# Kernel tuning notes

Hardware: AMD Instinct MI355X
Metric: run time of the kernel (lower is better)

Reference implementation:

```python
"""One inference step of a 2-layer hybrid streaming encoder trunk (chunk-causal, CHUNK=64).

Layer 0: short gated convolution mixer (LFM2 style) + SwiGLU FFN.
Layer 1: chunked band attention with clipped relative-position bias (U2 style) + SwiGLU FFN.
Every sub-layer is sandwich-normalised: x = x + RMSNorm_post(f(RMSNorm_pre(x))).

Inputs:
  x_prompt  (BATCH, SEQ, D_MODEL)        first SEQ frames of BATCH new streams (positions 0..SEQ-1)
  x_sample  (DEC_BATCH, DEC_SEQ, D_MODEL) next DEC_SEQ frames of DEC_BATCH running streams (positions PAST_LEN..)
  state_conv (N_CONV_LAYERS, DEC_BATCH, CONV_WIDTH-1, D_MODEL)  last 2 conv-input rows per stream
  cache_k, cache_v (N_ATTN_LAYERS, DEC_BATCH, min(BAND_PAST, PAST_LEN), N_HEADS, HEAD_DIM)
      K/V rows of the newest frames the chunk band can still read
  followed by all weights.

Output tuple:
  y_prompt            (BATCH, SEQ, D_MODEL)
  y_sample            (DEC_BATCH, DEC_SEQ, D_MODEL)
  new_state_conv_p    (N_CONV_LAYERS, BATCH, CONV_WIDTH-1, D_MODEL)   last 2 conv-input rows of the prompt
  new_state_conv_s    (N_CONV_LAYERS, DEC_BATCH, CONV_WIDTH-1, D_MODEL) updated conv buffer of the sample group
  new_cache_k_p, new_cache_v_p (N_ATTN_LAYERS, BATCH, min(BAND_PAST, SEQ), N_HEADS, HEAD_DIM)
  new_cache_k_s, new_cache_v_s (N_ATTN_LAYERS, DEC_BATCH, DEC_SEQ, N_HEADS, HEAD_DIM)  new K/V rows
"""
import jax, jax.numpy as jnp
from jax import lax

D_MODEL = 1024
BATCH = 32
SEQ = 2048
DEPTH = 2
DEC_BATCH = 32
DEC_SEQ = 32
PAST_LEN = 1024

CHUNK = 64
N_MIXERS = 2
N_CONV_LAYERS = (DEPTH + 1) // 2
N_ATTN_LAYERS = DEPTH // 2
CONV_WIDTH = 3
N_HEADS = 16
HEAD_DIM = D_MODEL // N_HEADS
PAST_CHUNKS = 8
BAND_PAST = PAST_CHUNKS * CHUNK
BAND = BAND_PAST + CHUNK
MAX_REL_DIST = 128
D_FF = ((8 * D_MODEL + 3 * 256 - 1) // (3 * 256)) * 256
NORM_EPS = 1e-6
NEG_INF = -1e30


def rmsnorm(x, g):
    xf = x.astype(jnp.float32)
    inv = lax.rsqrt(jnp.mean(xf * xf, axis=-1, keepdims=True) + NORM_EPS)
    return (xf * inv * g.astype(jnp.float32)).astype(x.dtype)


def swiglu_ffn(h, w_gate_up, w_down):
    g, u = jnp.split(h @ w_gate_up, 2, axis=-1)
    return (jax.nn.silu(g) * u) @ w_down


def short_conv_mixer(h, conv_buf, w_in, conv_w, w_out):
    b_gate, c_gate, xh = jnp.split(h @ w_in, 3, axis=-1)
    u = c_gate * xh
    u_ext = jnp.concatenate([conv_buf, u], axis=1)
    T = u.shape[1]
    y = conv_w[0] * u_ext[:, 0:T]
    for tap in range(1, CONV_WIDTH):
        y = y + conv_w[tap] * u_ext[:, tap:tap + T]
    out = (b_gate * y) @ w_out
    return out, u_ext[:, -(CONV_WIDTH - 1):]


def _qkv(h, w_qkv):
    B, T, _ = h.shape
    q, k, v = jnp.split(h @ w_qkv, 3, axis=-1)
    shp = (B, T, N_HEADS, HEAD_DIM)
    return q.reshape(shp), k.reshape(shp), v.reshape(shp)


def _rel_bias(table, q_pos, k_pos):
    rel = jnp.clip(q_pos[:, None] - k_pos[None, :], -MAX_REL_DIST, MAX_REL_DIST) + MAX_REL_DIST
    return table[:, rel].astype(jnp.float32)


def _attend(q, k, v, bias, valid):
    s = jnp.einsum('bqhd,bkhd->bhqk', q, k).astype(jnp.float32) * (HEAD_DIM ** -0.5) + bias
    s = jnp.where(valid, s, NEG_INF)
    p = jax.nn.softmax(s, axis=-1)
    return jnp.einsum('bhqk,bkhd->bqhd', p.astype(v.dtype), v)


def chunk_attention_prompt(h, w_qkv, w_o, table):
    B, S, _ = h.shape
    nc = S // CHUNK
    q, k, v = _qkv(h, w_qkv)
    q_chunks = q.reshape(B, nc, CHUNK, N_HEADS, HEAD_DIM)
    pad = ((0, 0), (BAND_PAST, 0), (0, 0), (0, 0))
    k_pad = jnp.pad(k, pad)
    v_pad = jnp.pad(v, pad)
    band_pos = jnp.arange(BAND)
    bias = _rel_bias(table, jnp.arange(CHUNK) + BAND_PAST, band_pos)

    def one_chunk(c):
        q_c = lax.dynamic_index_in_dim(q_chunks, c, axis=1, keepdims=False)
        k_c = lax.dynamic_slice_in_dim(k_pad, c * CHUNK, BAND, axis=1)
        v_c = lax.dynamic_slice_in_dim(v_pad, c * CHUNK, BAND, axis=1)
        valid = (c * CHUNK - BAND_PAST + band_pos) >= 0
        return _attend(q_c, k_c, v_c, bias, valid)

    o = lax.map(one_chunk, jnp.arange(nc))
    o = jnp.moveaxis(o, 0, 1).reshape(B, S, D_MODEL)
    rows = min(BAND_PAST, S)
    return o @ w_o, k[:, S - rows:], v[:, S - rows:]


def chunk_attention_sample(h, cache_k, cache_v, w_qkv, w_o, table):
    B, T, _ = h.shape
    R = cache_k.shape[1]
    q, k, v = _qkv(h, w_qkv)
    k_all = jnp.concatenate([cache_k, k], axis=1)
    v_all = jnp.concatenate([cache_v, v], axis=1)
    bias = _rel_bias(table, R + jnp.arange(T), jnp.arange(R + T))
    o = _attend(q, k_all, v_all, bias, True).reshape(B, T, D_MODEL)
    return o @ w_o, k, v


def setup_inputs(seed: int = 0) -> dict:
    key = jax.random.key(seed)
    ks = jax.random.split(key, 20)
    f32 = jnp.float32

    def nrm(k, shape, scale):
        return jax.random.normal(k, shape, f32) * scale

    kv_rows = min(BAND_PAST, PAST_LEN)
    d_inv = D_MODEL ** -0.5
    return {
        'x_prompt': nrm(ks[0], (BATCH, SEQ, D_MODEL), 1.0),
        'x_sample': nrm(ks[1], (DEC_BATCH, DEC_SEQ, D_MODEL), 1.0),
        'state_conv': nrm(ks[2], (N_CONV_LAYERS, DEC_BATCH, CONV_WIDTH - 1, D_MODEL), 1.0),
        'cache_k': nrm(ks[3], (N_ATTN_LAYERS, DEC_BATCH, kv_rows, N_HEADS, HEAD_DIM), 1.0),
        'cache_v': nrm(ks[4], (N_ATTN_LAYERS, DEC_BATCH, kv_rows, N_HEADS, HEAD_DIM), 1.0),
        'conv_w_in': nrm(ks[5], (N_CONV_LAYERS, D_MODEL, 3 * D_MODEL), d_inv),
        'conv_kernel': nrm(ks[6], (N_CONV_LAYERS, CONV_WIDTH, D_MODEL), CONV_WIDTH ** -0.5),
        'conv_w_out': nrm(ks[7], (N_CONV_LAYERS, D_MODEL, D_MODEL), d_inv),
        'attn_w_qkv': nrm(ks[8], (N_ATTN_LAYERS, D_MODEL, 3 * D_MODEL), d_inv),
        'attn_w_o': nrm(ks[9], (N_ATTN_LAYERS, D_MODEL, D_MODEL), d_inv),
        'attn_rel_bias': nrm(ks[10], (N_ATTN_LAYERS, N_HEADS, 2 * MAX_REL_DIST + 1), 0.5),
        'norm_mix_pre': 1.0 + nrm(ks[11], (DEPTH, D_MODEL), 0.05),
        'norm_mix_post': 1.0 + nrm(ks[12], (DEPTH, D_MODEL), 0.05),
        'norm_ffn_pre': 1.0 + nrm(ks[13], (DEPTH, D_MODEL), 0.05),
        'norm_ffn_post': 1.0 + nrm(ks[14], (DEPTH, D_MODEL), 0.05),
        'ffn_w_gate_up': nrm(ks[15], (DEPTH, D_MODEL, 2 * D_FF), d_inv),
        'ffn_w_down': nrm(ks[16], (DEPTH, D_FF, D_MODEL), D_FF ** -0.5),
    }


def reference(x_prompt, x_sample, state_conv, cache_k, cache_v, conv_w_in, conv_kernel, conv_w_out,
              attn_w_qkv, attn_w_o, attn_rel_bias, norm_mix_pre, norm_mix_post, norm_ffn_pre,
              norm_ffn_post, ffn_w_gate_up, ffn_w_down):
    xp, xs = x_prompt, x_sample
    conv_p, conv_s, kp_l, vp_l, ks_l, vs_l = [], [], [], [], [], []
    for i in range(DEPTH):
        j = i // N_MIXERS
        hp = rmsnorm(xp, norm_mix_pre[i])
        hs = rmsnorm(xs, norm_mix_pre[i])
        if i % N_MIXERS == 0:
            zero_buf = jnp.zeros((xp.shape[0], CONV_WIDTH - 1, D_MODEL), xp.dtype)
            mp, bp = short_conv_mixer(hp, zero_buf, conv_w_in[j], conv_kernel[j], conv_w_out[j])
            ms, bs = short_conv_mixer(hs, state_conv[j], conv_w_in[j], conv_kernel[j], conv_w_out[j])
            conv_p.append(bp)
            conv_s.append(bs)
        else:
            mp, kp, vp = chunk_attention_prompt(hp, attn_w_qkv[j], attn_w_o[j], attn_rel_bias[j])
            ms, kn, vn = chunk_attention_sample(hs, cache_k[j], cache_v[j], attn_w_qkv[j], attn_w_o[j],
                                                attn_rel_bias[j])
            kp_l.append(kp)
            vp_l.append(vp)
            ks_l.append(kn)
            vs_l.append(vn)
        xp = xp + rmsnorm(mp, norm_mix_post[i])
        xs = xs + rmsnorm(ms, norm_mix_post[i])
        fp = swiglu_ffn(rmsnorm(xp, norm_ffn_pre[i]), ffn_w_gate_up[i], ffn_w_down[i])
        fs = swiglu_ffn(rmsnorm(xs, norm_ffn_pre[i]), ffn_w_gate_up[i], ffn_w_down[i])
        xp = xp + rmsnorm(fp, norm_ffn_post[i])
        xs = xs + rmsnorm(fs, norm_ffn_post[i])
    return (xp, xs, jnp.stack(conv_p), jnp.stack(conv_s), jnp.stack(kp_l), jnp.stack(vp_l),
            jnp.stack(ks_l), jnp.stack(vs_l))
```

## Files before the change

### kernel.hip

```cpp
#include <hip/hip_runtime.h>
#include <hip/hip_cooperative_groups.h>
#include <cstdio>
#include <cstdint>
namespace cg = cooperative_groups;
namespace pg8 {
#define PG8_LAS __attribute__((address_space(3)))
typedef unsigned short bf16_t;
typedef short bf16x8 __attribute__((ext_vector_type(8)));
typedef float f32x4 __attribute__((ext_vector_type(4)));
typedef unsigned u32x4 __attribute__((ext_vector_type(4)));
constexpr int BM = 256, BK = 64, HALF = 128, HTB = HALF * BK * 2  , STAGE_BYTES = 8 * HTB, NXCD = 8, WGM = 8;

__host__ __device__ __forceinline__ int lds_byte(int r, int c) { const int st = (r >> 4) * 2 + (c >> 5), rr = r & 15, cc = c & 31, ob = rr * 64 + cc * 2; return st * 1024 + (ob ^ (((ob >> 9) & 1) << 5)); }
__host__ __device__ __forceinline__ void stage_rc(int b, int& R, int& C) { const int st = b / 1024, sb = b % 1024, swz = sb ^ (((sb >> 9) & 1) << 5); R = (st >> 1) * 16 + swz / 64; C = (st & 1) * 32 + (swz % 64) / 2; }
__host__ __device__ __forceinline__ int perm32(int rho) { const int n = rho >> 4, i = rho & 15; return 8 * (i >> 2) + 4 * n + (i & 3); }

struct Unit { int pm, pn; };
struct Gemm { const bf16_t* A; const bf16_t* Bt; int M, N, K; };

struct StaticOrder {
    int nM, nN, nwg, G, c;
    __host__ __device__ void init(int M, int N, int G_, int c_) { nM = M / BM; nN = N / BM; nwg = nM * nN; G = G_; c = c_; }
    __host__ __device__ bool next(int i, Unit& u) const {
        const long L = (long)i * G + c; if (L >= nwg) return false;
        int wgid = (int)L; { const int q = nwg / NXCD, r = nwg % NXCD, xcd = wgid % NXCD, off = wgid / NXCD; wgid = (xcd < r ? xcd * (q + 1) : r * (q + 1) + (xcd - r) * q) + off; }
        const int nig = WGM * nN, gid = wgid / nig, fm = gid * WGM, gsz = (nM - fm) < WGM ? (nM - fm) : WGM;
        u.pm = fm + ((wgid % nig) % gsz); u.pn = (wgid % nig) / gsz; return true;
    }
    __device__ __forceinline__ void a_ready(const Unit&) const {}
    __device__ __forceinline__ void done(const Unit&) const {}
};

__device__ __forceinline__ unsigned cvt_pk_bf16(float lo, float hi) { unsigned r; asm volatile("v_cvt_pk_bf16_f32 %0, %1, %2" : "=v"(r) : "v"(lo), "v"(hi)); return r; }
typedef float f32x2 __attribute__((ext_vector_type(2)));
__device__ __forceinline__ f32x2 gelu_pk(f32x2 v) {
    const f32x2 av = __builtin_elementwise_abs(v), d = av * 0.2316418882f + 1.0f;
    f32x2 t; t.x = __builtin_amdgcn_rcpf(d.x); t.y = __builtin_amdgcn_rcpf(d.y);
    f32x2 q = t * 0.5307027145f + (-0.7265760135f); q = q * t + 0.7107068705f; q = q * t + (-0.142248368f); q = q * t + 0.127414796f; q = q * t;
    const f32x2 s = (v * v) * (-0.72134752044f);
    f32x2 e; e.x = __builtin_amdgcn_exp2f(s.x); e.y = __builtin_amdgcn_exp2f(s.y);
    const f32x2 m = v * (q * e), r = v - m;
    f32x2 o; o.x = v.x < 0.f ? m.x : r.x; o.y = v.y < 0.f ? m.y : r.y; return o;
}

template <int ACT  > struct EpiBf16 {
    static constexpr bool PERM = true, AFTER_DRAIN = false; static_assert(ACT == 0 || ACT == 1, "EpiBf16: ACT is 0 (none) or 1 (gelu_pk)");
    bf16_t* O; int ldc; const float* bias; int split_cols; size_t split_stride; float scale0;
    __device__ __forceinline__ void operator()(const f32x4 (&acc)[2][2][4][2], const Unit& u, int wr, int wc, int fr, int fq) const {
        const int row0 = u.pm * BM + wr * 64 + fr; int colt = u.pn * BM; bf16_t* base = O;
        float sc = 1.f; if (split_cols) { const int t = colt / split_cols; base += (size_t)t * split_stride; colt -= t * split_cols; if (t == 0) sc = scale0; }
        const int col0 = colt + wc * 32 + 8 * fq, bcol0 = u.pn * BM + wc * 32 + 8 * fq;
        f32x4 bv[2][2];
#pragma unroll
        for (int bj = 0; bj < 2; ++bj)
#pragma unroll
            for (int n = 0; n < 2; ++n) bv[bj][n] = bias ? *(const f32x4*)(bias + bcol0 + bj * HALF + 4 * n) : (f32x4){0.f, 0.f, 0.f, 0.f};
#pragma unroll
        for (int ai = 0; ai < 2; ++ai)
#pragma unroll
            for (int m = 0; m < 4; ++m) { bf16_t* rowp = base + (size_t)(row0 + ai * HALF + m * 16) * ldc + col0;
#pragma unroll
                for (int bj = 0; bj < 2; ++bj) { f32x4 v0 = acc[ai][bj][m][0] + bv[bj][0], v1 = acc[ai][bj][m][1] + bv[bj][1];
                    if (ACT == 1) { f32x2 a = gelu_pk((f32x2){v0[0], v0[1]}), b = gelu_pk((f32x2){v0[2], v0[3]}), c = gelu_pk((f32x2){v1[0], v1[1]}), d = gelu_pk((f32x2){v1[2], v1[3]});
                        v0 = (f32x4){a.x, a.y, b.x, b.y}; v1 = (f32x4){c.x, c.y, d.x, d.y}; }
                    v0 = v0 * sc; v1 = v1 * sc; u32x4 w; w.x = cvt_pk_bf16(v0[0], v0[1]); w.y = cvt_pk_bf16(v0[2], v0[3]); w.z = cvt_pk_bf16(v1[0], v1[1]); w.w = cvt_pk_bf16(v1[2], v1[3]);
                    *(u32x4*)(rowp + bj * HALF) = w; } }
    }
};
template <class Epi, class Sched, bool ALIGN_EPI = false, bool SP2 = false>
__device__ __forceinline__ void gemm_phase(PG8_LAS unsigned char* lds, const Gemm g, const Sched& S, const Epi& E) {
    int tid_ = threadIdx.x; asm volatile("" : "+v"(tid_)); const int tid = tid_, wid = __builtin_amdgcn_readfirstlane(tid >> 6), lane = tid & 63, wr = wid >> 2, wc = wid & 3, fr = lane & 15, fq = lane >> 4;
    const int K = g.K, nt = K / BK;
    unsigned voffA[2], voffB[2];
#pragma unroll
    for (int i = 0; i < 2; ++i) { int R, C; stage_rc(tid * 16 + i * 8192, R, C); const int Rb = Epi::PERM ? ((R & ~31) + perm32(R & 31)) : R;
        voffA[i] = (unsigned)(R * K + C) * 2u; voffB[i] = (unsigned)(Rb * K + C) * 2u; }
    const size_t kstep = (size_t)(BK * 2);
    const size_t hstep = (size_t)HALF * K * 2;
    const size_t tstep = 2 * hstep;
    const unsigned ldsw = (unsigned)wid * 1024u;
    const int aoff = lds_byte(wr * 64 + fr, fq * 8), boff = lds_byte(wc * 32 + fr, fq * 8);
#define PG8_SA(b, h) (((b) * 2 + (h)) * HTB)
#define PG8_SB(b, h) ((4 + (b) * 2 + (h)) * HTB)
#define PG8_STAGE(bufoff, gbase, voff) do { _Pragma("unroll") for (int _i = 0; _i < 2; ++_i) \
        __builtin_amdgcn_global_load_lds((const unsigned*)((const char*)(gbase) + (voff)[_i]), (PG8_LAS unsigned*)(lds + (bufoff) + ldsw + _i * 8192), 16, 0, 0); } while (0)
#define PG8_LDA(dst, b, h) do { _Pragma("unroll") for (int m = 0; m < 4; ++m) _Pragma("unroll") for (int k = 0; k < 2; ++k) dst[m][k] = *(const PG8_LAS bf16x8*)(lds + PG8_SA(b, h) + aoff + m * 2048 + k * 1024); } while (0)
#define PG8_LDB(dst, b, h) do { _Pragma("unroll") for (int n = 0; n < 2; ++n) _Pragma("unroll") for (int k = 0; k < 2; ++k) dst[n][k] = *(const PG8_LAS bf16x8*)(lds + PG8_SB(b, h) + boff + n * 2048 + k * 1024); } while (0)
#define PG8_MMA(ai, bj, At, Bt) do { __builtin_amdgcn_s_setprio(1); _Pragma("unroll") for (int m = 0; m < 4; ++m) _Pragma("unroll") for (int n = 0; n < 2; ++n) _Pragma("unroll") for (int k = 0; k < 2; ++k) \
        acc[ai][bj][m][n] = __builtin_amdgcn_mfma_f32_16x16x32_bf16(Bt[n][k], At[m][k], acc[ai][bj][m][n], 0, 0, 0); __builtin_amdgcn_s_setprio(0); } while (0)
#define PG8_WAIT_V(n) asm volatile("s_waitcnt vmcnt(" #n ")" ::: "memory")
#define PG8_WAIT_L(n) asm volatile("s_waitcnt lgkmcnt(" #n ")" ::: "memory")
#define PG8_BAR __builtin_amdgcn_s_barrier()
#define PG8_SCHED __builtin_amdgcn_sched_barrier(0)
    Unit cur, nxt; int ui = 0;
    if (!S.next(0, cur)) return;
    f32x4 acc[2][2][4][2];
#pragma unroll
    for (int a = 0; a < 2; ++a)
#pragma unroll
        for (int b = 0; b < 2; ++b)
#pragma unroll
            for (int m = 0; m < 4; ++m)
#pragma unroll
                for (int n = 0; n < 2; ++n) acc[a][b][m][n] = (f32x4){0.f, 0.f, 0.f, 0.f};
    bf16x8 At[4][2], B0[2][2], B1[2][2];
    const char* cA = (const char*)g.A + (size_t)cur.pm * tstep; const char* cB = (const char*)g.Bt + (size_t)cur.pn * tstep;
    S.a_ready(cur);
    if constexpr (SP2) {
        PG8_STAGE(PG8_SB(0, 0), cB, voffB); PG8_STAGE(PG8_SB(0, 1), cB + hstep, voffB); PG8_STAGE(PG8_SA(0, 0), cA, voffA); PG8_STAGE(PG8_SA(0, 1), cA + hstep, voffA);
        if (wr == 1) PG8_BAR;
        PG8_WAIT_V(2); PG8_BAR;
        PG8_STAGE(PG8_SB(1, 0), cB + kstep, voffB); PG8_STAGE(PG8_SA(1, 0), cA + kstep, voffA); PG8_STAGE(PG8_SB(1, 1), cB + hstep + kstep, voffB);
        PG8_WAIT_V(6); PG8_BAR;
    } else {
        PG8_STAGE(PG8_SB(0, 0), cB, voffB); PG8_STAGE(PG8_SA(0, 0), cA, voffA); PG8_STAGE(PG8_SB(0, 1), cB + hstep, voffB); PG8_STAGE(PG8_SA(0, 1), cA + hstep, voffA);
        if (wr == 1) PG8_BAR;
        PG8_WAIT_V(4); PG8_BAR;
        PG8_STAGE(PG8_SB(1, 0), cB + kstep, voffB); PG8_STAGE(PG8_SA(1, 0), cA + kstep, voffA); PG8_STAGE(PG8_SB(1, 1), cB + hstep + kstep, voffB);
        PG8_WAIT_V(6); PG8_BAR;
    }
    for (;;) {
        const bool has_next = S.next(ui + 1, nxt);
        const char* nA = has_next ? (const char*)g.A + (size_t)nxt.pm * tstep : cA; const char* nB = has_next ? (const char*)g.Bt + (size_t)nxt.pn * tstep : cB;
        for (int t = 0; t < nt; t += 2) {
            const bool last = (t == nt - 2);
            const char* a1 = cA + (size_t)(t + 1) * kstep;
            const char* a2 = last ? nA : cA + (size_t)(t + 2) * kstep; const char* b2 = last ? nB : cB + (size_t)(t + 2) * kstep;
            const char* a3 = a2 + kstep; const char* b3 = b2 + kstep;
            if (last && has_next) S.a_ready(nxt);
            if constexpr (SP2) {
            PG8_LDB(B0, 0, 0); PG8_LDB(B1, 0, 1); PG8_SCHED; PG8_LDA(At, 0, 0); PG8_STAGE(PG8_SA(1, 1), a1 + hstep, voffA);
            PG8_WAIT_V(8); PG8_WAIT_L(0); PG8_BAR; PG8_MMA(0, 0, At, B0); PG8_MMA(0, 1, At, B1); PG8_BAR; PG8_SCHED;
            PG8_LDA(At, 0, 1); PG8_STAGE(PG8_SB(0, 0), b2, voffB); PG8_STAGE(PG8_SB(0, 1), b2 + hstep, voffB); PG8_STAGE(PG8_SA(0, 0), a2, voffA);
            PG8_WAIT_V(8); PG8_WAIT_L(0); PG8_BAR; PG8_MMA(1, 0, At, B0); PG8_MMA(1, 1, At, B1); PG8_BAR; PG8_SCHED;
            PG8_LDB(B0, 1, 0); PG8_LDB(B1, 1, 1); PG8_SCHED; PG8_LDA(At, 1, 0); PG8_STAGE(PG8_SA(0, 1), a2 + hstep, voffA);
            PG8_WAIT_V(8); PG8_WAIT_L(0); PG8_BAR; PG8_MMA(0, 0, At, B0); PG8_MMA(0, 1, At, B1); PG8_BAR; PG8_SCHED;
            PG8_LDA(At, 1, 1); PG8_STAGE(PG8_SB(1, 0), b3, voffB); PG8_STAGE(PG8_SB(1, 1), b3 + hstep, voffB); PG8_STAGE(PG8_SA(1, 0), a3, voffA);
            PG8_WAIT_V(8); PG8_WAIT_L(0); PG8_BAR; PG8_MMA(1, 0, At, B0); PG8_MMA(1, 1, At, B1); PG8_BAR; PG8_SCHED;
            } else {
            PG8_LDB(B0, 0, 0); PG8_SCHED; PG8_LDA(At, 0, 0); PG8_STAGE(PG8_SA(1, 1), a1 + hstep, voffA);
            PG8_WAIT_L(8); PG8_BAR; PG8_WAIT_L(0); PG8_MMA(0, 0, At, B0); PG8_BAR; PG8_SCHED;
            PG8_LDB(B1, 0, 1); PG8_STAGE(PG8_SB(0, 0), b2, voffB);
            PG8_BAR; PG8_WAIT_L(0); PG8_MMA(0, 1, At, B1); PG8_BAR;
            PG8_LDA(At, 0, 1); PG8_STAGE(PG8_SA(0, 0), a2, voffA);
            PG8_BAR; PG8_WAIT_L(0); PG8_MMA(1, 0, At, B0); PG8_BAR; PG8_SCHED;
            PG8_STAGE(PG8_SB(0, 1), b2 + hstep, voffB);
            PG8_WAIT_V(6); PG8_BAR; PG8_MMA(1, 1, At, B1); PG8_BAR;
            PG8_LDB(B0, 1, 0); PG8_SCHED; PG8_LDA(At, 1, 0); PG8_STAGE(PG8_SA(0, 1), a2 + hstep, voffA);
            PG8_WAIT_L(8); PG8_BAR; PG8_WAIT_L(0); PG8_MMA(0, 0, At, B0); PG8_BAR; PG8_SCHED;
            PG8_LDB(B1, 1, 1); PG8_STAGE(PG8_SB(1, 0), b3, voffB);
            PG8_BAR; PG8_WAIT_L(0); PG8_MMA(0, 1, At, B1); PG8_BAR;
            PG8_LDA(At, 1, 1); PG8_STAGE(PG8_SA(1, 0), a3, voffA);
            PG8_BAR; PG8_WAIT_L(0); PG8_MMA(1, 0, At, B0); PG8_BAR; PG8_SCHED;
            PG8_STAGE(PG8_SB(1, 1), b3 + hstep, voffB);
            PG8_WAIT_V(6); PG8_BAR; PG8_MMA(1, 1, At, B1); PG8_BAR;
            }
        }
        if constexpr (ALIGN_EPI) { if (wr == 0) PG8_BAR; }
        if constexpr (!Epi::AFTER_DRAIN) { E(acc, cur, wr, wc, fr, fq); S.done(cur); }
        if (!has_next) break;
#pragma unroll
        for (int a = 0; a < 2; ++a)
#pragma unroll
            for (int b = 0; b < 2; ++b)
#pragma unroll
                for (int m = 0; m < 4; ++m)
#pragma unroll
                    for (int n = 0; n < 2; ++n) acc[a][b][m][n] = (f32x4){0.f, 0.f, 0.f, 0.f};
        cur = nxt; cA = nA; cB = nB; ++ui;
        if constexpr (ALIGN_EPI) { if (wr == 1) PG8_BAR; }
    }
    PG8_WAIT_V(0);
    if constexpr (!ALIGN_EPI) { if (wr == 0) PG8_BAR; }
    PG8_BAR;
    if constexpr (Epi::AFTER_DRAIN) { E.fused(acc, cur, wr, wc, fr, fq, lds, wid, lane); S.done(cur); }
#undef PG8_SA
#undef PG8_SB
#undef PG8_STAGE
#undef PG8_LDA
#undef PG8_LDB
#undef PG8_MMA
#undef PG8_WAIT_V
#undef PG8_WAIT_L
#undef PG8_BAR
#undef PG8_SCHED
}
}

#define LAS __attribute__((address_space(3)))
typedef unsigned short bf16_t;
typedef unsigned u32x4 __attribute__((ext_vector_type(4)));
typedef unsigned u32x2 __attribute__((ext_vector_type(2)));
typedef float f32x4 __attribute__((ext_vector_type(4)));
typedef float f32x16 __attribute__((ext_vector_type(16)));
typedef short bf16x8 __attribute__((ext_vector_type(8)));
typedef short s16x4 __attribute__((ext_vector_type(4)));

constexpr int D = 1024, NB = 32, SEQ = 2048, DB = 32, DS = 32, NH = 16, HD = 64, DFF = 2816;
constexpr int MP = NB * SEQ;
constexpr int MS = DB * DS;
constexpr int M = MP + MS;
constexpr int CROWS = 512;
constexpr float EPS = 1e-6f;
constexpr float LOG2E = 1.4426950408889634f;
constexpr float QSCALE = 0.125f * LOG2E;
constexpr int NWAVES = 8;
#ifndef REP_KVOUT
#define REP_KVOUT 1
#endif
#ifndef REP_SAMPLE
#define REP_SAMPLE 1
#endif
#ifndef REP_PROMPT
#define REP_PROMPT 1
#endif

constexpr size_t O_Y = 0;
constexpr size_t O_CONVP = (size_t)M * D;
constexpr size_t O_CONVS = O_CONVP + 65536;
constexpr size_t O_KP = O_CONVS + 65536;
constexpr size_t O_VP = O_KP + (size_t)NB * CROWS * D;
constexpr size_t O_KS = O_VP + (size_t)NB * CROWS * D;
constexpr size_t O_VS = O_KS + (size_t)MS * D;
constexpr size_t O_END = O_VS + (size_t)MS * D;

constexpr size_t MiB = 1u << 20;
constexpr size_t WS_WIN = 0, WS_WOUT = 6 * MiB, WS_WGU0 = 8 * MiB, WS_WGU1 = 19 * MiB, WS_WD0 = 30 * MiB, WS_WD1 = 30 * MiB + 5632 * 1024,
                 WS_WQKV = 41 * MiB, WS_WO = 47 * MiB, WS_KC = 50 * MiB, WS_VC = 82 * MiB, WS_CTL = 120 * MiB;
constexpr size_t WS_XN = 128 * MiB, WS_A = 258 * MiB, WS_B = 388 * MiB, WS_C = 518 * MiB, WS_MO = 648 * MiB, WS_O = 128 * MiB  , WS_XR = 778 * MiB, WS_END = 908 * MiB;

constexpr int LDS_BYTES = 131072 + 8192, MISC_OFF = 131072 + 4096, CW_BAR = 4096  , CTL_BYTES = 65536;

__device__ __forceinline__ float bf2f(unsigned short b) { return __uint_as_float(((unsigned)b) << 16); }
__device__ __forceinline__ float bflo(unsigned w) { return __uint_as_float(w << 16); }
__device__ __forceinline__ float bfhi(unsigned w) { return __uint_as_float(w & 0xffff0000u); }
__device__ __forceinline__ unsigned pk2(float lo, float hi) { return pg8::cvt_pk_bf16(lo, hi); }
__device__ __forceinline__ float wave_sum(float v) {
#pragma unroll
    for (int o = 1; o < 64; o <<= 1) v += __shfl_xor(v, o);
    return v;
}

namespace pg8 {
struct EpiConvIn {
    static constexpr bool PERM = true, AFTER_DRAIN = false;
    bf16_t* Bg; bf16_t* U;
    __device__ __forceinline__ void operator()(const f32x4 (&acc)[2][2][4][2], const Unit& u, int wr, int wc, int fr, int fq) const {
        const int row0 = u.pm * BM + wr * 64 + fr;
        if (u.pn < 4) {
            const int col0 = u.pn * BM + wc * 32 + 8 * fq;
#pragma unroll
            for (int ai = 0; ai < 2; ++ai)
#pragma unroll
                for (int m = 0; m < 4; ++m) { bf16_t* rowp = Bg + (size_t)(row0 + ai * HALF + m * 16) * 1024 + col0;
#pragma unroll
                    for (int bj = 0; bj < 2; ++bj) { const f32x4 v0 = acc[ai][bj][m][0], v1 = acc[ai][bj][m][1];
                        u32x4 w; w.x = cvt_pk_bf16(v0[0], v0[1]); w.y = cvt_pk_bf16(v0[2], v0[3]); w.z = cvt_pk_bf16(v1[0], v1[1]); w.w = cvt_pk_bf16(v1[2], v1[3]);
                        *(u32x4*)(rowp + bj * HALF) = w; } }
        } else {
            const int col0 = (u.pn - 4) * HALF + wc * 32 + 8 * fq;
#pragma unroll
            for (int ai = 0; ai < 2; ++ai)
#pragma unroll
                for (int m = 0; m < 4; ++m) { bf16_t* rowp = U + (size_t)(row0 + ai * HALF + m * 16) * 1024 + col0;
                    const f32x4 v0 = acc[ai][0][m][0] * acc[ai][1][m][0], v1 = acc[ai][0][m][1] * acc[ai][1][m][1];
                    u32x4 w; w.x = cvt_pk_bf16(v0[0], v0[1]); w.y = cvt_pk_bf16(v0[2], v0[3]); w.z = cvt_pk_bf16(v1[0], v1[1]); w.w = cvt_pk_bf16(v1[2], v1[3]);
                    *(u32x4*)(rowp) = w; }
        }
    }
};
struct EpiSwiGLU {
    static constexpr bool PERM = true, AFTER_DRAIN = false;
    bf16_t* H;
    __device__ __forceinline__ float act(float g, float uu) const { return g * uu * __builtin_amdgcn_rcpf(1.0f + __builtin_amdgcn_exp2f(-1.4426950408889634f * g)); }
    __device__ __forceinline__ void operator()(const f32x4 (&acc)[2][2][4][2], const Unit& u, int wr, int wc, int fr, int fq) const {
        const int row0 = u.pm * BM + wr * 64 + fr;
        const int col0 = u.pn * HALF + wc * 32 + 8 * fq;
#pragma unroll
        for (int ai = 0; ai < 2; ++ai)
#pragma unroll
            for (int m = 0; m < 4; ++m) { bf16_t* rowp = H + (size_t)(row0 + ai * HALF + m * 16) * 2816 + col0;
                const f32x4 g0 = acc[ai][0][m][0], g1 = acc[ai][0][m][1], u0 = acc[ai][1][m][0], u1 = acc[ai][1][m][1];
                u32x4 w; w.x = cvt_pk_bf16(act(g0[0], u0[0]), act(g0[1], u0[1])); w.y = cvt_pk_bf16(act(g0[2], u0[2]), act(g0[3], u0[3]));
                w.z = cvt_pk_bf16(act(g1[0], u1[0]), act(g1[1], u1[1])); w.w = cvt_pk_bf16(act(g1[2], u1[2]), act(g1[3], u1[3]));
                *(u32x4*)(rowp) = w; }
    }
};
}

struct Args {
    const float *x_prompt, *x_sample, *state_conv, *cache_k, *cache_v, *conv_w_in, *conv_kernel, *conv_w_out, *attn_w_qkv, *attn_w_o, *attn_rel_bias,
        *norm_mix_pre, *norm_mix_post, *norm_ffn_pre, *norm_ffn_post, *ffn_w_gate_up, *ffn_w_down;
    float* out; unsigned char* ws;
};

template <int MODE> __device__ __forceinline__ int dest_row(int n) {
    if (MODE == 1) { const int hh = n / DFF, rem = n - hh * DFF; return ((rem >> 7) << 8) + (hh << 7) + (rem & 127); }
    if (MODE == 2) { if (n < 1024) return n; const int np = n - 1024, hh = np >> 10, rem = np & 1023; return 1024 + ((rem >> 7) << 8) + (hh << 7) + (rem & 127); }
    return n;
}
template <int MODE> __device__ __forceinline__ void transpose_item(const float* W, int K, int N, bf16_t* WT, LAS float* scr, int item, int lane) {
    const int nblk = N / 32, kb = item / nblk, nb = item % nblk, k0 = 64 * kb, n0 = 32 * nb;
#pragma unroll 8
    for (int i = 0; i < 32; ++i) { const int kk = 2 * i + (lane >> 5); scr[kk * 33 + (lane & 31)] = W[(size_t)(k0 + kk) * N + n0 + (lane & 31)]; }
    asm volatile("s_waitcnt lgkmcnt(0)" ::: "memory");
    const int c = lane & 7; const int drow = dest_row<MODE>(n0);
#pragma unroll
    for (int j = 0; j < 4; ++j) { const int n = (lane >> 3) + 8 * j; const LAS float* s = scr + (8 * c) * 33 + n;
        u32x4 o; o.x = pk2(s[0 * 33], s[1 * 33]); o.y = pk2(s[2 * 33], s[3 * 33]); o.z = pk2(s[4 * 33], s[5 * 33]); o.w = pk2(s[6 * 33], s[7 * 33]);
        *(u32x4*)(WT + (size_t)(drow + n) * K + k0 + 8 * c) = o; }
    asm volatile("s_waitcnt lgkmcnt(0)" ::: "memory");
}

__device__ __forceinline__ void norm_row(const float* xrow, const float* g, bf16_t* orow, int lane) {
    const f32x4* xr = (const f32x4*)xrow + lane; const f32x4* gr = (const f32x4*)g + lane;
    f32x4 v[4]; float s = 0.f;
#pragma unroll
    for (int j = 0; j < 4; ++j) { v[j] = xr[64 * j]; s += (v[j].x * v[j].x + v[j].y * v[j].y) + (v[j].z * v[j].z + v[j].w * v[j].w); }
    const float inv = 1.0f / sqrtf(wave_sum(s) * (1.f / D) + EPS);
    u32x2* o8 = (u32x2*)orow + lane;
#pragma unroll
    for (int j = 0; j < 4; ++j) { const f32x4 gg = gr[64 * j]; u32x2 w; w.x = pk2(v[j].x * inv * gg.x, v[j].y * inv * gg.y); w.y = pk2(v[j].z * inv * gg.z, v[j].w * inv * gg.w); o8[64 * j] = w; }
}
template <int XIN, int XOUT> __device__ __forceinline__ void res_pass(const Args& a, const bf16_t* MO, bf16_t* XR, bf16_t* XN, float* Y, const float* gp, const float* gn, int gw, int NGW, int lane) {
    const f32x4* gr = (const f32x4*)gp + lane;
    for (int m0 = gw; m0 < M; m0 += 2 * NGW) {
        int mm[2]; mm[0] = m0; mm[1] = (m0 + NGW < M) ? m0 + NGW : m0;
        f32x4 mv[2][4], xv[2][4]; float s[2] = {0.f, 0.f};
#pragma unroll
        for (int k = 0; k < 2; ++k) {
            const int m = mm[k];
            const u32x2* mr = (const u32x2*)(MO + (size_t)m * D) + lane;
#pragma unroll
            for (int j = 0; j < 4; ++j) { const u32x2 w = mr[64 * j]; mv[k][j] = (f32x4){bflo(w.x), bfhi(w.x), bflo(w.y), bfhi(w.y)}; }
            if (XIN == 0) { const float* xr = m < MP ? a.x_prompt + (size_t)m * D : a.x_sample + (size_t)(m - MP) * D;
#pragma unroll
                for (int j = 0; j < 4; ++j) xv[k][j] = ((const f32x4*)xr + lane)[64 * j];
            } else { const u32x2* xr = (const u32x2*)(XR + (size_t)m * D) + lane;
#pragma unroll
                for (int j = 0; j < 4; ++j) { const u32x2 w = xr[64 * j]; xv[k][j] = (f32x4){bflo(w.x), bfhi(w.x), bflo(w.y), bfhi(w.y)}; } }
        }
#pragma unroll
        for (int k = 0; k < 2; ++k)
#pragma unroll
            for (int j = 0; j < 4; ++j) s[k] += (mv[k][j].x * mv[k][j].x + mv[k][j].y * mv[k][j].y) + (mv[k][j].z * mv[k][j].z + mv[k][j].w * mv[k][j].w);
        float inv[2], s2[2] = {0.f, 0.f};
#pragma unroll
        for (int k = 0; k < 2; ++k) inv[k] = 1.0f / sqrtf(wave_sum(s[k]) * (1.f / D) + EPS);
#pragma unroll
        for (int k = 0; k < 2; ++k)
#pragma unroll
            for (int j = 0; j < 4; ++j) { const f32x4 gg = gr[64 * j]; xv[k][j] = xv[k][j] + mv[k][j] * inv[k] * gg;
                s2[k] += (xv[k][j].x * xv[k][j].x + xv[k][j].y * xv[k][j].y) + (xv[k][j].z * xv[k][j].z + xv[k][j].w * xv[k][j].w); }
        if (XOUT == 1) {
#pragma unroll
            for (int k = 0; k < 2; ++k) { f32x4* xo = (f32x4*)(Y + (size_t)mm[k] * D) + lane;
#pragma unroll
                for (int j = 0; j < 4; ++j) xo[64 * j] = xv[k][j]; }
        } else {
            const f32x4* g2 = (const f32x4*)gn + lane;
#pragma unroll
            for (int k = 0; k < 2; ++k) {
                const float inv2 = 1.0f / sqrtf(wave_sum(s2[k]) * (1.f / D) + EPS);
                u32x2* xo = (u32x2*)(XR + (size_t)mm[k] * D) + lane; u32x2* o8 = (u32x2*)(XN + (size_t)mm[k] * D) + lane;
#pragma unroll
                for (int j = 0; j < 4; ++j) { const f32x4 gg = g2[64 * j]; const f32x4 x = xv[k][j];
                    u32x2 wx; wx.x = pk2(x.x, x.y); wx.y = pk2(x.z, x.w); xo[64 * j] = wx;
                    u32x2 w; w.x = pk2(x.x * inv2 * gg.x, x.y * inv2 * gg.y); w.y = pk2(x.z * inv2 * gg.z, x.w * inv2 * gg.w); o8[64 * j] = w; }
            }
        }
    }
}

namespace att {
__device__ __forceinline__ int crow(int i, int h) { return (i & 3) + 8 * (i >> 2) + 4 * h; }
typedef short v4i16_t __attribute__((ext_vector_type(4)));
__device__ __forceinline__ s16x4 vtr(const LAS unsigned char* p) { return __builtin_bit_cast(s16x4, __builtin_amdgcn_ds_read_tr16_b64_v4i16((LAS v4i16_t*)p)); }
struct Item { const bf16_t* q; const bf16_t* kc; const bf16_t* vc; const bf16_t* kn; const bf16_t* vn; bf16_t* o; float* kso; float* vso; int nc, kt0, kt1, qpos0, head; };

__device__ __forceinline__ void load_tile(const Item& it, int kt, int lane, bf16x8 (&kf)[4], u32x4 (&vr)[4]) {
    const int r = lane & 31, h = lane >> 5;
    const bf16_t* kp = kt < it.nc ? it.kc + (size_t)kt * 32 * 1024 : it.kn + (size_t)(kt - it.nc) * 32 * 1024;
    const bf16_t* vp = kt < it.nc ? it.vc + (size_t)kt * 32 * 1024 : it.vn + (size_t)(kt - it.nc) * 32 * 1024;
#pragma unroll
    for (int s = 0; s < 4; ++s) kf[s] = *(const bf16x8*)(kp + (size_t)r * 1024 + 16 * s + 8 * h);
#pragma unroll
    for (int i = 0; i < 4; ++i) vr[i] = *(const u32x4*)(vp + (size_t)((lane >> 3) + 8 * i) * 1024 + (lane & 7) * 8);
}

__device__ __forceinline__ void attn_item(const Item& it, LAS unsigned char* vlds, LAS float* tab, const float* table, int lane) {
    const int r = lane & 31, h = lane >> 5;
    asm volatile("s_waitcnt lgkmcnt(0)" ::: "memory");
    for (int i = lane; i < 257; i += 64) tab[i] = table[it.head * 257 + i] * LOG2E;
    bf16x8 qf[4];
#pragma unroll
    for (int s = 0; s < 4; ++s) qf[s] = *(const bf16x8*)(it.q + (size_t)r * 1024 + 16 * s + 8 * h);
    f32x16 o0, o1;
#pragma unroll
    for (int i = 0; i < 16; ++i) { o0[i] = 0.f; o1[i] = 0.f; }
    float mrun = -1e30f, lrun = 0.f;
    asm volatile("s_waitcnt lgkmcnt(0)" ::: "memory");
    const float cfar = tab[256];
    const int qpos = it.qpos0 + r;
    const int i16 = lane & 15, q4 = i16 >> 2, p4 = i16 & 3, g = (lane >> 4) & 1;
    const LAS unsigned char* trbase = vlds + (4 * h + q4) * 128 + (16 * g + 4 * p4) * 2;
    bf16x8 kf[4]; u32x4 vr[4];
    load_tile(it, it.kt0, lane, kf, vr);
    for (int kt = it.kt0; kt < it.kt1; ++kt) {
        bf16x8 kn_[4]; u32x4 vn_[4];
        if (kt + 1 < it.kt1) load_tile(it, kt + 1, lane, kn_, vn_);
        else {
#pragma unroll
            for (int s = 0; s < 4; ++s) { kn_[s] = kf[s]; vn_[s] = vr[s]; }
        }
        asm volatile("s_waitcnt lgkmcnt(0)" ::: "memory");
#pragma unroll
        for (int i = 0; i < 4; ++i) *(LAS u32x4*)(vlds + ((lane >> 3) + 8 * i) * 128 + (lane & 7) * 16) = vr[i];
        f32x16 p;
#pragma unroll
        for (int i = 0; i < 16; ++i) p[i] = 0.f;
#pragma unroll
        for (int s = 0; s < 4; ++s) p = __builtin_amdgcn_mfma_f32_32x32x16_bf16(kf[s], qf[s], p, 0, 0, 0);
        const int kb = 32 * kt;
        if (it.qpos0 - (kb + 31) >= 128) {
#pragma unroll
            for (int i = 0; i < 16; ++i) p[i] += cfar;
        } else {
#pragma unroll
            for (int i = 0; i < 16; ++i) { int dd = qpos - (kb + crow(i, h)); dd = dd < -128 ? -128 : (dd > 128 ? 128 : dd); p[i] += tab[dd + 128]; }
        }
        float tm = p[0];
#pragma unroll
        for (int i = 1; i < 16; ++i) tm = fmaxf(tm, p[i]);
        tm = fmaxf(tm, __shfl_xor(tm, 32));
        const float mnew = fmaxf(mrun, tm);
        const float sc = __builtin_amdgcn_exp2f(mrun - mnew);
        mrun = mnew;
        float ps = 0.f;
#pragma unroll
        for (int i = 0; i < 16; ++i) { p[i] = __builtin_amdgcn_exp2f(p[i] - mnew); ps += p[i]; }
        lrun = lrun * sc + ps;
#pragma unroll
        for (int i = 0; i < 16; ++i) { o0[i] *= sc; o1[i] *= sc; }
        u32x4 w0, w1;
        w0.x = pk2(p[0], p[1]); w0.y = pk2(p[2], p[3]); w0.z = pk2(p[4], p[5]); w0.w = pk2(p[6], p[7]);
        w1.x = pk2(p[8], p[9]); w1.y = pk2(p[10], p[11]); w1.z = pk2(p[12], p[13]); w1.w = pk2(p[14], p[15]);
        const bf16x8 pf0 = __builtin_bit_cast(bf16x8, w0), pf1 = __builtin_bit_cast(bf16x8, w1);
        asm volatile("s_waitcnt lgkmcnt(0)" ::: "memory");
#pragma unroll
        for (int s = 0; s < 2; ++s) {
            const s16x4 a_lo = vtr(trbase + (16 * s) * 128), a_hi = vtr(trbase + (16 * s + 8) * 128);
            const s16x4 b_lo = vtr(trbase + (16 * s) * 128 + 64), b_hi = vtr(trbase + (16 * s + 8) * 128 + 64);
            const bf16x8 va = __builtin_shufflevector(a_lo, a_hi, 0, 1, 2, 3, 4, 5, 6, 7), vb = __builtin_shufflevector(b_lo, b_hi, 0, 1, 2, 3, 4, 5, 6, 7);
            o0 = __builtin_amdgcn_mfma_f32_32x32x16_bf16(va, s == 0 ? pf0 : pf1, o0, 0, 0, 0);
            o1 = __builtin_amdgcn_mfma_f32_32x32x16_bf16(vb, s == 0 ? pf0 : pf1, o1, 0, 0, 0);
        }
#pragma unroll
        for (int s = 0; s < 4; ++s) { kf[s] = kn_[s]; vr[s] = vn_[s]; }
    }
    if (it.kso) {
        load_tile(it, it.nc, lane, kf, vr);
#pragma unroll
        for (int s = 0; s < 4; ++s) { const u32x4 w = __builtin_bit_cast(u32x4, kf[s]); float* d = it.kso + (size_t)r * 1024 + 16 * s + 8 * h;
            *(f32x4*)d = (f32x4){bflo(w.x), bfhi(w.x), bflo(w.y), bfhi(w.y)}; *(f32x4*)(d + 4) = (f32x4){bflo(w.z), bfhi(w.z), bflo(w.w), bfhi(w.w)}; }
#pragma unroll
        for (int i = 0; i < 4; ++i) { const u32x4 w = vr[i]; float* d = it.vso + (size_t)((lane >> 3) + 8 * i) * 1024 + (lane & 7) * 8;
            *(f32x4*)d = (f32x4){bflo(w.x), bfhi(w.x), bflo(w.y), bfhi(w.y)}; *(f32x4*)(d + 4) = (f32x4){bflo(w.z), bfhi(w.z), bflo(w.w), bfhi(w.w)}; }
    }
    lrun += __shfl_xor(lrun, 32);
    const float inv = 1.0f / lrun;
    bf16_t* orow = it.o + (size_t)r * 1024 + 4 * h;
#pragma unroll
    for (int g4 = 0; g4 < 4; ++g4) {
        u32x2 a, b;
        a.x = pk2(o0[4 * g4] * inv, o0[4 * g4 + 1] * inv); a.y = pk2(o0[4 * g4 + 2] * inv, o0[4 * g4 + 3] * inv);
        b.x = pk2(o1[4 * g4] * inv, o1[4 * g4 + 1] * inv); b.y = pk2(o1[4 * g4 + 2] * inv, o1[4 * g4 + 3] * inv);
        *(u32x2*)(orow + 8 * g4) = a; *(u32x2*)(orow + 32 + 8 * g4) = b;
    }
}

constexpr int KROW = 144, KTILE = 64 * KROW, VTILE = 64 * 128, A_K = 0, A_V = 2 * KTILE, A_TAB = A_V + 2 * VTILE, A_SLOT = A_TAB + 1296;
__device__ __forceinline__ float max3f(float a, float b, float c) { float r; asm("v_max3_f32 %0, %1, %2, %3" : "=v"(r) : "v"(a), "v"(b), "v"(c)); return r; }
__device__ __forceinline__ void attn_unit(int b, int hh, int cq, const bf16_t* Qg, const bf16_t* Kg, const bf16_t* Vg, bf16_t* Og, float* kout, float* vout, const float* table, LAS unsigned char* lds, int tid, int lane, int wave) {
    constexpr float THR = 8.0f;
    const int r = lane & 31, h = lane >> 5;
    const int c = 4 * cq + (wave >> 1), half = wave & 1;
    const int j0 = (4 * cq - 8) > 0 ? (4 * cq - 8) : 0, j1 = 4 * cq + 3;
    const size_t rb = (size_t)b * SEQ;
    LAS float* tab = (LAS float*)(lds + A_TAB);
    if (tid < 324) tab[tid] = table[hh * 257 + (tid < 256 ? tid : 256)] * LOG2E;
    const int lrow = tid >> 3, lch = tid & 7;
    const bf16_t* kgp = Kg + (rb + lrow) * D + hh * HD + lch * 8; const bf16_t* vgp = Vg + (rb + lrow) * D + hh * HD + lch * 8;
    const int kwoff = A_K + lrow * KROW + lch * 16, vwoff = A_V + lrow * 128 + ((lch ^ (((lrow >> 1) & 1) << 2)) << 4);
    const long korow = (long)b * CROWS - (SEQ - CROWS) + lrow; float* kop = kout + korow * D + hh * HD + lch * 8; float* vop = vout + korow * D + hh * HD + lch * 8;
#define ATT_KVOUT(tile) do { if (cq >= 6 && (tile) >= 4 * cq) { float* kd = kop + (long)(tile) * 64 * D; float* vd = vop + (long)(tile) * 64 * D; \
        *(f32x4*)kd = (f32x4){bflo(kreg.x), bfhi(kreg.x), bflo(kreg.y), bfhi(kreg.y)}; *(f32x4*)(kd + 4) = (f32x4){bflo(kreg.z), bfhi(kreg.z), bflo(kreg.w), bfhi(kreg.w)}; \
        *(f32x4*)vd = (f32x4){bflo(vreg.x), bfhi(vreg.x), bflo(vreg.y), bfhi(vreg.y)}; *(f32x4*)(vd + 4) = (f32x4){bflo(vreg.z), bfhi(vreg.z), bflo(vreg.w), bfhi(vreg.w)}; } } while (0)
    u32x4 kreg = *(const u32x4*)(kgp + (size_t)j0 * 64 * D), vreg = *(const u32x4*)(vgp + (size_t)j0 * 64 * D);
    bf16x8 qf[4];
    const bf16_t* qp = Qg + (rb + 64 * c + 32 * half + r) * D + hh * HD + 8 * h;
#pragma unroll
    for (int s = 0; s < 4; ++s) qf[s] = *(const bf16x8*)(qp + 16 * s);
    *(LAS u32x4*)(lds + kwoff) = kreg; *(LAS u32x4*)(lds + vwoff) = vreg;
    ATT_KVOUT(j0);
    kreg = *(const u32x4*)(kgp + (size_t)(j0 + 1) * 64 * D); vreg = *(const u32x4*)(vgp + (size_t)(j0 + 1) * 64 * D);
    f32x16 o0, o1;
#pragma unroll
    for (int i = 0; i < 16; ++i) { o0[i] = 0.f; o1[i] = 0.f; }
    float mrun = 0.f, lrun = 0.f;
    const int i16 = lane & 15, q4 = i16 >> 2, p4 = i16 & 3, g = (lane >> 4) & 1;
    const int troff = A_V + (4 * h + q4) * 128 + ((32 * g) ^ (((q4 >> 1) & 1) << 6)) + 8 * p4;
    const int kroff = A_K + r * KROW + 16 * h;
    __syncthreads();
    const float cfar = tab[256];
    f32x16 negf;
#pragma unroll
    for (int i = 0; i < 16; ++i) negf[i] = cfar;
    asm volatile("" : "+v"(negf));
    const int qpos = 64 * c + 32 * half + r;
    bool first = true;
    for (int j = j0; j <= j1; ++j) {
        const int bufk = ((j - j0) & 1) * KTILE, bufv = ((j - j0) & 1) * VTILE;
        if (j < j1) { const int nbk = ((j + 1 - j0) & 1) * KTILE, nbv = ((j + 1 - j0) & 1) * VTILE; *(LAS u32x4*)(lds + nbk + kwoff) = kreg; *(LAS u32x4*)(lds + nbv + vwoff) = vreg; ATT_KVOUT(j + 1); }
        if (j + 2 <= j1) { kreg = *(const u32x4*)(kgp + (size_t)(j + 2) * 64 * D); vreg = *(const u32x4*)(vgp + (size_t)(j + 2) * 64 * D); }
        if (j >= c - 8 && j <= c) {
            f32x16 p0, p1;
            bf16x8 ka[4], kb[4];
#pragma unroll
            for (int s = 0; s < 4; ++s) { ka[s] = *(const LAS bf16x8*)(lds + bufk + kroff + 32 * s); kb[s] = *(const LAS bf16x8*)(lds + bufk + kroff + 32 * KROW + 32 * s); }
            if (j <= c - 3) {
                p0 = __builtin_amdgcn_mfma_f32_32x32x16_bf16(ka[0], qf[0], negf, 0, 0, 0);
                p1 = __builtin_amdgcn_mfma_f32_32x32x16_bf16(kb[0], qf[0], negf, 0, 0, 0);
            } else {
                const LAS float* tb = tab + (qpos - 64 * j - 4 * h + 128 - 59);
#pragma unroll
                for (int i = 0; i < 16; ++i) { p0[i] = tb[59 - ((i & 3) + 8 * (i >> 2))] - mrun; p1[i] = tb[59 - 32 - ((i & 3) + 8 * (i >> 2))] - mrun; }
                p0 = __builtin_amdgcn_mfma_f32_32x32x16_bf16(ka[0], qf[0], p0, 0, 0, 0);
                p1 = __builtin_amdgcn_mfma_f32_32x32x16_bf16(kb[0], qf[0], p1, 0, 0, 0);
            }
#pragma unroll
            for (int s = 1; s < 4; ++s) {
                p0 = __builtin_amdgcn_mfma_f32_32x32x16_bf16(ka[s], qf[s], p0, 0, 0, 0);
                p1 = __builtin_amdgcn_mfma_f32_32x32x16_bf16(kb[s], qf[s], p1, 0, 0, 0);
            }
            float ta = max3f(p0[0], p0[1], p1[0]), tb2 = max3f(p0[2], p0[3], p1[1]);
            ta = max3f(ta, p1[2], p1[3]);
#pragma unroll
            for (int i = 4; i < 16; i += 4) { ta = max3f(ta, p0[i], p0[i + 1]); tb2 = max3f(tb2, p0[i + 2], p0[i + 3]); ta = max3f(ta, p1[i], p1[i + 1]); tb2 = max3f(tb2, p1[i + 2], p1[i + 3]); }
            float tm = fmaxf(ta, tb2);
            { auto rr = __builtin_amdgcn_permlane32_swap(__float_as_uint(tm), __float_as_uint(tm), false, false); tm = fmaxf(__uint_as_float(rr[0]), __uint_as_float(rr[1])); }
            if (first || __any(tm > THR)) {
                const float dl = first ? tm : fmaxf(tm, 0.f); mrun += dl;
                const float sc = __builtin_amdgcn_exp2f(-dl); lrun *= sc;
#pragma unroll
                for (int i = 0; i < 16; ++i) { p0[i] -= dl; p1[i] -= dl; o0[i] *= sc; o1[i] *= sc; negf[i] = cfar - mrun; }
                asm volatile("" : "+v"(negf));
                first = false;
            }
            float ps0 = 0.f, ps1 = 0.f;
#pragma unroll
            for (int i = 0; i < 16; ++i) { p0[i] = __builtin_amdgcn_exp2f(p0[i]); p1[i] = __builtin_amdgcn_exp2f(p1[i]); ps0 += p0[i]; ps1 += p1[i]; }
            lrun += ps0 + ps1;
            u32x4 w0, w1, w2, w3;
            w0.x = pk2(p0[0], p0[1]); w0.y = pk2(p0[2], p0[3]); w0.z = pk2(p0[4], p0[5]); w0.w = pk2(p0[6], p0[7]);
            w1.x = pk2(p0[8], p0[9]); w1.y = pk2(p0[10], p0[11]); w1.z = pk2(p0[12], p0[13]); w1.w = pk2(p0[14], p0[15]);
            w2.x = pk2(p1[0], p1[1]); w2.y = pk2(p1[2], p1[3]); w2.z = pk2(p1[4], p1[5]); w2.w = pk2(p1[6], p1[7]);
            w3.x = pk2(p1[8], p1[9]); w3.y = pk2(p1[10], p1[11]); w3.z = pk2(p1[12], p1[13]); w3.w = pk2(p1[14], p1[15]);
            const bf16x8 pf[4] = {__builtin_bit_cast(bf16x8, w0), __builtin_bit_cast(bf16x8, w1), __builtin_bit_cast(bf16x8, w2), __builtin_bit_cast(bf16x8, w3)};
#pragma unroll
            for (int ks = 0; ks < 4; ++ks) {
                const LAS unsigned char* tb = lds + bufv + troff + ks * 16 * 128;
                const s16x4 a_lo = vtr(tb), a_hi = vtr(tb + 8 * 128);
                const LAS unsigned char* tb1 = lds + bufv + (troff ^ 64) + ks * 16 * 128;
                const s16x4 b_lo = vtr(tb1), b_hi = vtr(tb1 + 8 * 128);
                const bf16x8 va = __builtin_shufflevector(a_lo, a_hi, 0, 1, 2, 3, 4, 5, 6, 7), vb = __builtin_shufflevector(b_lo, b_hi, 0, 1, 2, 3, 4, 5, 6, 7);
                o0 = __builtin_amdgcn_mfma_f32_32x32x16_bf16(va, pf[ks], o0, 0, 0, 0);
                o1 = __builtin_amdgcn_mfma_f32_32x32x16_bf16(vb, pf[ks], o1, 0, 0, 0);
            }
        }
        asm volatile("s_waitcnt lgkmcnt(0)\n\ts_barrier" ::: "memory");
    }
    lrun += __shfl_xor(lrun, 32);
    const float inv = 1.0f / lrun;
    bf16_t* orow = Og + (rb + 64 * c + 32 * half + r) * D + hh * HD + 4 * h;
#pragma unroll
    for (int g4 = 0; g4 < 4; ++g4) {
        u32x2 x, y;
        x.x = pk2(o0[4 * g4] * inv, o0[4 * g4 + 1] * inv); x.y = pk2(o0[4 * g4 + 2] * inv, o0[4 * g4 + 3] * inv);
        y.x = pk2(o1[4 * g4] * inv, o1[4 * g4 + 1] * inv); y.y = pk2(o1[4 * g4 + 2] * inv, o1[4 * g4 + 3] * inv);
        *(u32x2*)(orow + 8 * g4) = x; *(u32x2*)(orow + 32 + 8 * g4) = y;
    }
#undef ATT_KVOUT
}
}

#define XB_TMO      128
#define XB_XCNT(j)  (256  + 64 * (j))
#define XB_XSUB(j)  (1280 + 64 * (j))
#define XB_XGEN(j)  (2304 + 64 * (j))
#define XB_TOP      3328
#define XB_TOPGEN   3392
#define XCD_BAR_WORDS 3456
#define XB_SPIN_CAP (1u << 18)

__device__ __forceinline__ unsigned xb_ld(unsigned* p)              { return __hip_atomic_load(p, __ATOMIC_RELAXED, __HIP_MEMORY_SCOPE_AGENT); }
__device__ __forceinline__ unsigned xb_add(unsigned* p, unsigned v) { return __hip_atomic_fetch_add(p, v, __ATOMIC_RELAXED, __HIP_MEMORY_SCOPE_AGENT); }
__device__ __forceinline__ unsigned xb_xcc_id() { return (unsigned)__builtin_amdgcn_s_getreg((3 << 11) | 20) & 0xFu; }
#define XB_SPIN(cond, bar) do { unsigned _sp = 0; while (cond) { __builtin_amdgcn_s_sleep(1); \
    if ((++_sp & 255u) == 0u) { if (xb_ld(&(bar)[XB_TMO])) break; if (_sp > XB_SPIN_CAP) { atomicAdd(&(bar)[XB_TMO], 1u); break; } } } } while (0)

struct XcdBarrier {
    unsigned* bar; unsigned x;
    volatile LAS unsigned* st;
};

__device__ __forceinline__ XcdBarrier xcd_barrier_post(unsigned* bar, volatile LAS unsigned* st) {
    XcdBarrier b; b.bar = bar; b.x = xb_xcc_id(); b.st = st;
    if (threadIdx.x == 0) (void)xb_add(&bar[XB_XCNT(b.x)], 1u);
    return b;
}
__device__ __forceinline__ void xcd_barrier_complete(unsigned* bar, unsigned x, unsigned& nloc, unsigned& nx) {
    const unsigned G = gridDim.x * gridDim.y * gridDim.z;
    unsigned sum, cnt, mine, sp = 0u;
    for (;;) {
        sum = 0u; cnt = 0u; mine = 0u;
#pragma unroll
        for (unsigned j = 0; j < 16; ++j) { const unsigned c = xb_ld(&bar[XB_XCNT(j)]); sum += c; cnt += (c > 0u) ? 1u : 0u; mine = (j == x) ? c : mine; }
        if (sum == G) break;
        __builtin_amdgcn_s_sleep(1);
        if ((++sp & 255u) == 0u) { if (xb_ld(&bar[XB_TMO])) break; if (sp > XB_SPIN_CAP) { atomicAdd(&bar[XB_TMO], 1u); break; } }
    }
    nloc = mine > 0u ? mine : 1u; nx = cnt > 0u ? cnt : 1u;
}

__device__ __forceinline__ void xcd_barrier(const XcdBarrier& b) {
    asm volatile("s_waitcnt vmcnt(0)" ::: "memory");
    __syncthreads();
    if (threadIdx.x == 0) {
        unsigned* bar = b.bar;
        __builtin_amdgcn_s_waitcnt(0);
        unsigned nloc = b.st[0], nx = b.st[1];
        if (nloc == 0u) { xcd_barrier_complete(bar, b.x, nloc, nx); b.st[0] = nloc; b.st[1] = nx; }
        const unsigned old = xb_add(&bar[XB_XSUB(b.x)], 1u);
        const unsigned gen = old / nloc;
        if (old + 1u == (gen + 1u) * nloc) {
            __builtin_amdgcn_fence(__ATOMIC_RELEASE, "agent");
            asm volatile("s_waitcnt vmcnt(0)" ::: "memory");
            const unsigned og = xb_add(&bar[XB_TOP], 1u);
            const unsigned tg = og / nx;
            if (og + 1u == (tg + 1u) * nx) xb_add(&bar[XB_TOPGEN], 1u);
            else XB_SPIN(xb_ld(&bar[XB_TOPGEN]) == tg, bar);
            __builtin_amdgcn_fence(__ATOMIC_ACQUIRE, "agent");
            xb_add(&bar[XB_XGEN(b.x)], 1u);
            asm volatile("s_waitcnt vmcnt(0)" ::: "memory");
        } else {
            XB_SPIN(xb_ld(&bar[XB_XGEN(b.x)]) == gen, bar);
            __builtin_amdgcn_fence(__ATOMIC_ACQUIRE, "agent");
            asm volatile("s_waitcnt vmcnt(0)" ::: "memory");
        }
    }
    __syncthreads();
}


__global__ void __launch_bounds__(NWAVES * 64, 2) fwd_kernel(Args a) {
    extern __shared__ __attribute__((aligned(16))) unsigned char lds_raw[];
    cg::grid_group grid = cg::this_grid();
    LAS unsigned char* lds = (LAS unsigned char*)lds_raw;
    const int tid = threadIdx.x, lane = tid & 63, wave = __builtin_amdgcn_readfirstlane(tid >> 6);
    const int G = gridDim.x, gw = blockIdx.x * NWAVES + wave, NGW = G * NWAVES;
    unsigned char* ws = a.ws;
    bf16_t* Win_t = (bf16_t*)(ws + WS_WIN); bf16_t* Wout_t = (bf16_t*)(ws + WS_WOUT);
    bf16_t* Wgu_t0 = (bf16_t*)(ws + WS_WGU0); bf16_t* Wgu_t1 = (bf16_t*)(ws + WS_WGU1);
    bf16_t* Wd_t0 = (bf16_t*)(ws + WS_WD0); bf16_t* Wd_t1 = (bf16_t*)(ws + WS_WD1);
    bf16_t* Wqkv_t = (bf16_t*)(ws + WS_WQKV); bf16_t* Wo_t = (bf16_t*)(ws + WS_WO);
    bf16_t* KC = (bf16_t*)(ws + WS_KC); bf16_t* VC = (bf16_t*)(ws + WS_VC);
    bf16_t* XN = (bf16_t*)(ws + WS_XN); bf16_t* BA = (bf16_t*)(ws + WS_A); bf16_t* BB = (bf16_t*)(ws + WS_B); bf16_t* BC = (bf16_t*)(ws + WS_C);
    bf16_t* MO = (bf16_t*)(ws + WS_MO); bf16_t* OB = (bf16_t*)(ws + WS_O); bf16_t* HB = BA; bf16_t* XR = (bf16_t*)(ws + WS_XR);
    float* Y = a.out + O_Y;
    unsigned* qctr = (unsigned*)(ws + WS_CTL);
    { volatile LAS unsigned* st0 = (volatile LAS unsigned*)(lds + MISC_OFF); if (tid < 16) st0[tid] = 0u; }
    __syncthreads();
    XcdBarrier bar = xcd_barrier_post((unsigned*)(ws + WS_CTL) + CW_BAR, (volatile LAS unsigned*)(lds + MISC_OFF) + 8);

    {
        LAS float* scr = (LAS float*)(lds + wave * 16384);
        constexpr int I_IN = 16 * 96, I_OUT = 16 * 32, I_GU = 16 * 176, I_D = 44 * 32;
        constexpr int NITEMS = 2 * I_IN + 2 * I_OUT + 2 * I_GU + 2 * I_D;
        for (int it = gw; it < NITEMS; it += NGW) {
            int r = it;
            if (r < I_IN) { transpose_item<2>(a.conv_w_in, D, 3 * D, Win_t, scr, r, lane); continue; } r -= I_IN;
            if (r < I_OUT) { transpose_item<0>(a.conv_w_out, D, D, Wout_t, scr, r, lane); continue; } r -= I_OUT;
            if (r < I_GU) { transpose_item<1>(a.ffn_w_gate_up, D, 2 * DFF, Wgu_t0, scr, r, lane); continue; } r -= I_GU;
            if (r < I_GU) { transpose_item<1>(a.ffn_w_gate_up + (size_t)D * 2 * DFF, D, 2 * DFF, Wgu_t1, scr, r, lane); continue; } r -= I_GU;
            if (r < I_D) { transpose_item<0>(a.ffn_w_down, DFF, D, Wd_t0, scr, r, lane); continue; } r -= I_D;
            if (r < I_D) { transpose_item<0>(a.ffn_w_down + (size_t)DFF * D, DFF, D, Wd_t1, scr, r, lane); continue; } r -= I_D;
            if (r < I_IN) { transpose_item<0>(a.attn_w_qkv, D, 3 * D, Wqkv_t, scr, r, lane); continue; } r -= I_IN;
            transpose_item<0>(a.attn_w_o, D, D, Wo_t, scr, r, lane);
        }
        {
            const size_t n8 = (size_t)DB * CROWS * D / 8; const size_t gt = (size_t)blockIdx.x * (NWAVES * 64) + tid, NT = (size_t)G * NWAVES * 64;
            for (size_t i = gt; i < 2 * n8; i += NT) {
                const float* src = i < n8 ? a.cache_k + i * 8 : a.cache_v + (i - n8) * 8; bf16_t* dst = i < n8 ? KC + i * 8 : VC + (i - n8) * 8;
                const f32x4 v0 = *(const f32x4*)src, v1 = *(const f32x4*)(src + 4);
                u32x4 w; w.x = pk2(v0.x, v0.y); w.y = pk2(v0.z, v0.w); w.z = pk2(v1.x, v1.y); w.w = pk2(v1.z, v1.w);
                *(u32x4*)dst = w;
            }
        }
        for (int m = gw; m < M; m += NGW) { const float* xr = m < MP ? a.x_prompt + (size_t)m * D : a.x_sample + (size_t)(m - MP) * D; norm_row(xr, a.norm_mix_pre, XN + (size_t)m * D, lane); }
    }
    grid.sync();
    { pg8::Gemm g{XN, Win_t, M, 3 * D, D}; pg8::StaticOrder S; S.init(M, 3 * D, G, (int)blockIdx.x); pg8::EpiConvIn E{BA, BB};
      pg8::gemm_phase<pg8::EpiConvIn, pg8::StaticOrder, true, true>(lds, g, S, E); }
    xcd_barrier(bar);
    {
        const f32x4* wp = (const f32x4*)a.conv_kernel + lane;
        f32x4 w0[4], w1[4], w2[4];
#pragma unroll
        for (int j = 0; j < 4; ++j) { w0[j] = wp[64 * j]; w1[j] = wp[256 + 64 * j]; w2[j] = wp[512 + 64 * j]; }
        for (int blk = gw; blk < M / 4; blk += NGW) {
            const int m0 = blk * 4; const bool samp = m0 >= MP; const int t0 = samp ? ((m0 - MP) & 31) : (m0 & 2047); const int b = samp ? ((m0 - MP) >> 5) : (m0 >> 11); const int T = samp ? DS : SEQ;
            const u32x2* up = (const u32x2*)(BB + (size_t)m0 * D) + lane; const u32x2* bp = (const u32x2*)(BA + (size_t)m0 * D) + lane;
            u32x2 ur[6][4], br[4][4];
#pragma unroll
            for (int k = 2; k < 6; ++k)
#pragma unroll
                for (int j = 0; j < 4; ++j) { ur[k][j] = up[(k - 2) * 256 + 64 * j]; br[k - 2][j] = bp[(k - 2) * 256 + 64 * j]; }
            f32x4 h0[4], h1[4];
            if (t0 > 0) {
#pragma unroll
                for (int j = 0; j < 4; ++j) { const u32x2 a0 = up[64 * j - 512], a1 = up[64 * j - 256];
                    h0[j] = (f32x4){bflo(a0.x), bfhi(a0.x), bflo(a0.y), bfhi(a0.y)}; h1[j] = (f32x4){bflo(a1.x), bfhi(a1.x), bflo(a1.y), bfhi(a1.y)}; }
            } else if (samp) {
                const f32x4* st = (const f32x4*)(a.state_conv + (size_t)b * 2 * D) + lane;
#pragma unroll
                for (int j = 0; j < 4; ++j) { h0[j] = st[64 * j]; h1[j] = st[256 + 64 * j]; }
            } else {
#pragma unroll
                for (int j = 0; j < 4; ++j) { h0[j] = (f32x4){0.f, 0.f, 0.f, 0.f}; h1[j] = h0[j]; }
            }
            u32x2* yo = (u32x2*)(BC + (size_t)m0 * D) + lane;
            float* so = (t0 == T - 4) ? a.out + (samp ? O_CONVS : O_CONVP) + (size_t)b * 2 * D : nullptr;
#pragma unroll
            for (int j = 0; j < 4; ++j) {
                f32x4 u2 = h0[j], u1 = h1[j];
#pragma unroll
                for (int k = 0; k < 4; ++k) {
                    const u32x2 uw = ur[k + 2][j]; const f32x4 u0 = (f32x4){bflo(uw.x), bfhi(uw.x), bflo(uw.y), bfhi(uw.y)};
                    const u32x2 bw = br[k][j]; const f32x4 bg = (f32x4){bflo(bw.x), bfhi(bw.x), bflo(bw.y), bfhi(bw.y)};
                    const f32x4 y = bg * (w0[j] * u2 + w1[j] * u1 + w2[j] * u0);
                    u32x2 o; o.x = pk2(y.x, y.y); o.y = pk2(y.z, y.w); yo[k * 256 + 64 * j] = o;
                    if (so && k >= 2) *((f32x4*)(so + (size_t)(k - 2) * D) + lane + 64 * j) = u0;
                    u2 = u1; u1 = u0;
                }
            }
        }
    }
    xcd_barrier(bar);
    { pg8::Gemm g{BC, Wout_t, M, D, D}; pg8::StaticOrder S; S.init(M, D, G, (int)blockIdx.x); pg8::EpiBf16<0> E{MO, D, nullptr, 0, 0, 1.f};
      pg8::gemm_phase<pg8::EpiBf16<0>, pg8::StaticOrder, true, true>(lds, g, S, E); }
    xcd_barrier(bar);
    res_pass<0, 0>(a, MO, XR, XN, Y, a.norm_mix_post, a.norm_ffn_pre, gw, NGW, lane);
    xcd_barrier(bar);
    { pg8::Gemm g{XN, Wgu_t0, M, 2 * DFF, D}; pg8::StaticOrder S; S.init(M, 2 * DFF, G, (int)blockIdx.x); pg8::EpiSwiGLU E{HB};
      pg8::gemm_phase<pg8::EpiSwiGLU, pg8::StaticOrder, true, true>(lds, g, S, E); }
    xcd_barrier(bar);
    { pg8::Gemm g{HB, Wd_t0, M, D, DFF}; pg8::StaticOrder S; S.init(M, D, G, (int)blockIdx.x); pg8::EpiBf16<0> E{MO, D, nullptr, 0, 0, 1.f};
      pg8::gemm_phase<pg8::EpiBf16<0>, pg8::StaticOrder, true, true>(lds, g, S, E); }
    xcd_barrier(bar);
    res_pass<1, 0>(a, MO, XR, XN, Y, a.norm_ffn_post, a.norm_mix_pre + D, gw, NGW, lane);
    xcd_barrier(bar);
    { pg8::Gemm g{XN, Wqkv_t, M, 3 * D, D}; pg8::StaticOrder S; S.init(M, 3 * D, G, (int)blockIdx.x);
      pg8::EpiBf16<0> E{BA, D, nullptr, D, (size_t)(WS_B - WS_A) / 2, QSCALE};
      pg8::gemm_phase<pg8::EpiBf16<0>, pg8::StaticOrder, true, true>(lds, g, S, E); }
    xcd_barrier(bar);
    {
        constexpr int NGS1 = (DB * NH) / 8, NPU1 = NB * NH * 8, NGS = NGS1 * REP_SAMPLE, NPU = NPU1 * REP_PROMPT;
        LAS unsigned char* vlds = lds + wave * 4096; LAS float* tabw = (LAS float*)(lds + 32768 + wave * 1088);
        volatile LAS int* slot = (volatile LAS int*)(lds + 65536);
        if (tid == 0) *slot = (int)atomicAdd(qctr, 1u);
        __syncthreads();
        int wi = *slot;
        __syncthreads();
        while (wi < NGS + NPU) {
            int nxt = 0;
            if (tid == 0) nxt = (int)atomicAdd(qctr, 1u);
            if (wi < NGS) {
                att::Item it;
                const int si = (wi % NGS1) * 8 + wave, b = si >> 4, hh = si & 15;
                const size_t rb = (size_t)MP + (size_t)b * DS;
                it.q = BA + rb * D + hh * HD; it.o = OB + rb * D + hh * HD;
                it.kc = KC + (size_t)b * CROWS * D + hh * HD; it.vc = VC + (size_t)b * CROWS * D + hh * HD; it.kn = BB + rb * D + hh * HD; it.vn = BC + rb * D + hh * HD; it.nc = CROWS / 32;
                it.kt0 = 0; it.kt1 = CROWS / 32 + 1; it.qpos0 = CROWS; it.head = hh;
                it.kso = (wi < NGS1) ? a.out + O_KS + (size_t)b * DS * D + hh * HD : nullptr; it.vso = a.out + O_VS + (size_t)b * DS * D + hh * HD;
                att::attn_item(it, vlds, tabw, a.attn_rel_bias, lane);
            } else {
                const int u = (wi - NGS) % NPU1, bh = u >> 3, cq = 7 - (u & 7);
                att::attn_unit(bh >> 4, bh & 15, cq, BA, BB, BC, OB, a.out + O_KP, a.out + O_VP, a.attn_rel_bias, lds, tid, lane, wave);
            }
            __syncthreads();
            if (tid == 0) *slot = nxt;
            __syncthreads();
            wi = *slot;
        }
    }
    xcd_barrier(bar);
    { pg8::Gemm g{OB, Wo_t, M, D, D}; pg8::StaticOrder S; S.init(M, D, G, (int)blockIdx.x); pg8::EpiBf16<0> E{MO, D, nullptr, 0, 0, 1.f};
      pg8::gemm_phase<pg8::EpiBf16<0>, pg8::StaticOrder, true, true>(lds, g, S, E); }
    xcd_barrier(bar);
    res_pass<1, 0>(a, MO, XR, XN, Y, a.norm_mix_post + D, a.norm_ffn_pre + D, gw, NGW, lane);
    xcd_barrier(bar);
    { pg8::Gemm g{XN, Wgu_t1, M, 2 * DFF, D}; pg8::StaticOrder S; S.init(M, 2 * DFF, G, (int)blockIdx.x); pg8::EpiSwiGLU E{HB};
      pg8::gemm_phase<pg8::EpiSwiGLU, pg8::StaticOrder, true, true>(lds, g, S, E); }
    xcd_barrier(bar);
    { pg8::Gemm g{HB, Wd_t1, M, D, DFF}; pg8::StaticOrder S; S.init(M, D, G, (int)blockIdx.x); pg8::EpiBf16<0> E{MO, D, nullptr, 0, 0, 1.f};
      pg8::gemm_phase<pg8::EpiBf16<0>, pg8::StaticOrder, true, true>(lds, g, S, E); }
    xcd_barrier(bar);
    res_pass<1, 1>(a, MO, XR, XN, Y, a.norm_ffn_post + D, nullptr, gw, NGW, lane);
}

extern "C" void kernel_launch(void* const* d_in, const int* in_sizes, int n_in, void* d_out, int out_size, void* d_ws, size_t ws_size, hipStream_t stream) {
    static int grid = 0;
    if (grid == 0) {
        if (n_in != 17 || (size_t)out_size != O_END || ws_size < WS_END) { fprintf(stderr, "kernel_launch: unexpected shapes n_in %d out %d ws %zu\n", n_in, out_size, ws_size); grid = -1; return; }
        int dev = 0, cus = 0, per_cu = 0;
        hipGetDevice(&dev); hipDeviceGetAttribute(&cus, hipDeviceAttributeMultiprocessorCount, dev);
        if (hipFuncSetAttribute((const void*)fwd_kernel, hipFuncAttributeMaxDynamicSharedMemorySize, LDS_BYTES) != hipSuccess) { fprintf(stderr, "kernel_launch: hipFuncSetAttribute failed\n"); grid = -1; return; }
        if (hipOccupancyMaxActiveBlocksPerMultiprocessor(&per_cu, (const void*)fwd_kernel, NWAVES * 64, LDS_BYTES) != hipSuccess || per_cu < 1) { fprintf(stderr, "kernel_launch: occupancy query says %d\n", per_cu); per_cu = 1; }
        (void)hipGetLastError();
        grid = cus;
    }
    if (grid < 0) return;
    if (hipMemsetAsync((char*)d_ws + WS_CTL, 0, CTL_BYTES, stream) != hipSuccess) { fprintf(stderr, "kernel_launch: memset failed\n"); return; }
    Args a{};
    const float** p = (const float**)&a;
    for (int i = 0; i < 17; ++i) p[i] = (const float*)d_in[i];
    a.out = (float*)d_out; a.ws = (unsigned char*)d_ws;
    void* args[] = {&a};
    hipError_t e = hipLaunchCooperativeKernel((const void*)fwd_kernel, dim3(grid), dim3(NWAVES * 64), args, LDS_BYTES, stream);
    if (e != hipSuccess) fprintf(stderr, "cooperative launch failed: %s (grid %d)\n", hipGetErrorString(e), grid);
}
```

Baseline: 4.194 ms.

## Split-K the sample-row tail of N=D GEMMs and read fp32 KV cache directly

The N=1024 GEMMs (conv out, FFN down, attention out) now handle prompt rows with the normal tiling. The 1024 sample rows form a tail tile set that is split along K (4 or 11 ways) into fp32 partial buffers, which the residual pass sums before normalising. This spreads the small tail across more workgroups to reduce load imbalance in those phases. It also drops the separate fp32-to-bf16 KV-cache conversion pass by converting on load inside the attention item, and adds prefetch of the next row in res_pass. The cost is extra fp32 partial traffic and reduction work, plus more register pressure from the DERIVE re-materialisation.

```diff
diff --git a/kernel.hip b/kernel.hip
--- a/kernel.hip
+++ b/kernel.hip
@@ -15,8 +15,8 @@
 __host__ __device__ __forceinline__ void stage_rc(int b, int& R, int& C) { const int st = b / 1024, sb = b % 1024, swz = sb ^ (((sb >> 9) & 1) << 5); R = (st >> 1) * 16 + swz / 64; C = (st & 1) * 32 + (swz % 64) / 2; }
 __host__ __device__ __forceinline__ int perm32(int rho) { const int n = rho >> 4, i = rho & 15; return 8 * (i >> 2) + 4 * n + (i & 3); }
 
-struct Unit { int pm, pn; };
-struct Gemm { const bf16_t* A; const bf16_t* Bt; int M, N, K; };
+struct Unit { int pm, pn; int kb; };
+struct Gemm { const bf16_t* A; const bf16_t* Bt; int M, N, K; int ld; };
 
 struct StaticOrder {
     int nM, nN, nwg, G, c;
@@ -25,7 +25,7 @@
         const long L = (long)i * G + c; if (L >= nwg) return false;
         int wgid = (int)L; { const int q = nwg / NXCD, r = nwg % NXCD, xcd = wgid % NXCD, off = wgid / NXCD; wgid = (xcd < r ? xcd * (q + 1) : r * (q + 1) + (xcd - r) * q) + off; }
         const int nig = WGM * nN, gid = wgid / nig, fm = gid * WGM, gsz = (nM - fm) < WGM ? (nM - fm) : WGM;
-        u.pm = fm + ((wgid % nig) % gsz); u.pn = (wgid % nig) / gsz; return true;
+        u.pm = fm + ((wgid % nig) % gsz); u.pn = (wgid % nig) / gsz; u.kb = 0; return true;
     }
     __device__ __forceinline__ void a_ready(const Unit&) const {}
     __device__ __forceinline__ void done(const Unit&) const {}
@@ -70,7 +70,7 @@
 template <class Epi, class Sched, bool ALIGN_EPI = false, bool SP2 = false>
 __device__ __forceinline__ void gemm_phase(PG8_LAS unsigned char* lds, const Gemm g, const Sched& S, const Epi& E) {
     int tid_ = threadIdx.x; asm volatile("" : "+v"(tid_)); const int tid = tid_, wid = __builtin_amdgcn_readfirstlane(tid >> 6), lane = tid & 63, wr = wid >> 2, wc = wid & 3, fr = lane & 15, fq = lane >> 4;
-    const int K = g.K, nt = K / BK;
+    const int K = g.ld, nt = g.K / BK;
     unsigned voffA[2], voffB[2];
 #pragma unroll
     for (int i = 0; i < 2; ++i) { int R, C; stage_rc(tid * 16 + i * 8192, R, C); const int Rb = Epi::PERM ? ((R & ~31) + perm32(R & 31)) : R;
@@ -104,7 +104,7 @@
 #pragma unroll
                 for (int n = 0; n < 2; ++n) acc[a][b][m][n] = (f32x4){0.f, 0.f, 0.f, 0.f};
     bf16x8 At[4][2], B0[2][2], B1[2][2];
-    const char* cA = (const char*)g.A + (size_t)cur.pm * tstep; const char* cB = (const char*)g.Bt + (size_t)cur.pn * tstep;
+    const char* cA = (const char*)g.A + (size_t)cur.pm * tstep + cur.kb; const char* cB = (const char*)g.Bt + (size_t)cur.pn * tstep + cur.kb;
     S.a_ready(cur);
     if constexpr (SP2) {
         PG8_STAGE(PG8_SB(0, 0), cB, voffB); PG8_STAGE(PG8_SB(0, 1), cB + hstep, voffB); PG8_STAGE(PG8_SA(0, 0), cA, voffA); PG8_STAGE(PG8_SA(0, 1), cA + hstep, voffA);
@@ -121,7 +121,7 @@
     }
     for (;;) {
         const bool has_next = S.next(ui + 1, nxt);
-        const char* nA = has_next ? (const char*)g.A + (size_t)nxt.pm * tstep : cA; const char* nB = has_next ? (const char*)g.Bt + (size_t)nxt.pn * tstep : cB;
+        const char* nA = has_next ? (const char*)g.A + (size_t)nxt.pm * tstep + nxt.kb : cA; const char* nB = has_next ? (const char*)g.Bt + (size_t)nxt.pn * tstep + nxt.kb : cB;
         for (int t = 0; t < nt; t += 2) {
             const bool last = (t == nt - 2);
             const char* a1 = cA + (size_t)(t + 1) * kstep;
@@ -226,7 +226,7 @@
 
 constexpr size_t MiB = 1u << 20;
 constexpr size_t WS_WIN = 0, WS_WOUT = 6 * MiB, WS_WGU0 = 8 * MiB, WS_WGU1 = 19 * MiB, WS_WD0 = 30 * MiB, WS_WD1 = 30 * MiB + 5632 * 1024,
-                 WS_WQKV = 41 * MiB, WS_WO = 47 * MiB, WS_KC = 50 * MiB, WS_VC = 82 * MiB, WS_CTL = 120 * MiB;
+                 WS_WQKV = 41 * MiB, WS_WO = 47 * MiB, WS_PART = 50 * MiB  , WS_CTL = 120 * MiB;
 constexpr size_t WS_XN = 128 * MiB, WS_A = 258 * MiB, WS_B = 388 * MiB, WS_C = 518 * MiB, WS_MO = 648 * MiB, WS_O = 128 * MiB  , WS_XR = 778 * MiB, WS_END = 908 * MiB;
 
 constexpr int LDS_BYTES = 131072 + 8192, MISC_OFF = 131072 + 4096, CW_BAR = 4096  , CTL_BYTES = 65536;
@@ -286,6 +286,28 @@
                 *(u32x4*)(rowp) = w; }
     }
 };
+struct TailOrder {
+    int nsplit, ksub_bytes, G, c;
+    __device__ __forceinline__ bool next(int i, Unit& u) const { const int L = i * G + c; if (L >= 16 * nsplit) return false; const int ks = L >> 4, t = L & 15; u.pm = 256 + (t & 3); u.pn = t >> 2; u.kb = ks * ksub_bytes; return true; }
+    __device__ __forceinline__ void a_ready(const Unit&) const {}
+    __device__ __forceinline__ void done(const Unit&) const {}
+};
+struct EpiPartF32 {
+    static constexpr bool PERM = false, AFTER_DRAIN = false;
+    float* P; int ksub_bytes;
+    __device__ __forceinline__ void operator()(const f32x4 (&acc)[2][2][4][2], const Unit& u, int wr, int wc, int fr, int fq) const {
+        const int ks = u.kb / ksub_bytes; const int row0 = (u.pm - 256) * BM + wr * 64 + fr, col0 = u.pn * BM + wc * 32 + 4 * fq;
+        float* base = P + (size_t)ks * 1024 * 1024;
+#pragma unroll
+        for (int ai = 0; ai < 2; ++ai)
+#pragma unroll
+            for (int m = 0; m < 4; ++m) { float* rowp = base + (size_t)(row0 + ai * HALF + m * 16) * 1024 + col0;
+#pragma unroll
+                for (int bj = 0; bj < 2; ++bj)
+#pragma unroll
+                    for (int n = 0; n < 2; ++n) *(f32x4*)(rowp + bj * HALF + n * 16) = acc[ai][bj][m][n]; }
+    }
+};
 }
 
 struct Args {
@@ -322,28 +344,45 @@
 #pragma unroll
     for (int j = 0; j < 4; ++j) { const f32x4 gg = gr[64 * j]; u32x2 w; w.x = pk2(v[j].x * inv * gg.x, v[j].y * inv * gg.y); w.y = pk2(v[j].z * inv * gg.z, v[j].w * inv * gg.w); o8[64 * j] = w; }
 }
-template <int XIN, int XOUT> __device__ __forceinline__ void res_pass(const Args& a, const bf16_t* MO, bf16_t* XR, bf16_t* XN, float* Y, const float* gp, const float* gn, int gw, int NGW, int lane) {
+template <int XIN> struct ResRaw { u32x2 m[2][4]; f32x4 xf[2][4]; u32x2 xb[2][4]; };
+template <int XIN> __device__ __forceinline__ void res_load(ResRaw<XIN>& R, const Args& a, const bf16_t* MO, const bf16_t* XR, const float* part, int nsplit, int m0, int NGW, int lane) {
+#pragma unroll
+    for (int k = 0; k < 2; ++k) {
+        const int m = (k == 0) ? m0 : ((m0 + NGW < M) ? m0 + NGW : m0);
+        if (m >= MP) {
+            const f32x4* pp = (const f32x4*)(part + (size_t)(m - MP) * D) + lane;
+#pragma unroll
+            for (int j = 0; j < 4; ++j) { f32x4 sacc = pp[64 * j];
+                for (int ks = 1; ks < nsplit; ++ks) sacc = sacc + pp[(size_t)ks * 262144 + 64 * j];
+                u32x2 w; w.x = pk2(sacc.x, sacc.y); w.y = pk2(sacc.z, sacc.w); R.m[k][j] = w; }
+        } else {
+            const u32x2* mr = (const u32x2*)(MO + (size_t)m * D) + lane;
+#pragma unroll
+            for (int j = 0; j < 4; ++j) R.m[k][j] = mr[64 * j];
+        }
+        if (XIN == 0) { const float* xr = m < MP ? a.x_prompt + (size_t)m * D : a.x_sample + (size_t)(m - MP) * D;
+#pragma unroll
+            for (int j = 0; j < 4; ++j) R.xf[k][j] = ((const f32x4*)xr + lane)[64 * j];
+        } else { const u32x2* xr = (const u32x2*)(XR + (size_t)m * D) + lane;
+#pragma unroll
+            for (int j = 0; j < 4; ++j) R.xb[k][j] = xr[64 * j]; }
+    }
+}
+template <int XIN, int XOUT> __device__ __forceinline__ void res_pass(const Args& a, const bf16_t* MO, bf16_t* XR, bf16_t* XN, float* Y, const float* gp, const float* gn, const float* part, int nsplit, int gw, int NGW, int lane) {
     const f32x4* gr = (const f32x4*)gp + lane;
+    ResRaw<XIN> nx;
+    if (gw < M) res_load<XIN>(nx, a, MO, XR, part, nsplit, gw, NGW, lane);
     for (int m0 = gw; m0 < M; m0 += 2 * NGW) {
         int mm[2]; mm[0] = m0; mm[1] = (m0 + NGW < M) ? m0 + NGW : m0;
+        const ResRaw<XIN> cur = nx;
+        if (m0 + 2 * NGW < M) res_load<XIN>(nx, a, MO, XR, part, nsplit, m0 + 2 * NGW, NGW, lane);
         f32x4 mv[2][4], xv[2][4]; float s[2] = {0.f, 0.f};
 #pragma unroll
-        for (int k = 0; k < 2; ++k) {
-            const int m = mm[k];
-            const u32x2* mr = (const u32x2*)(MO + (size_t)m * D) + lane;
-#pragma unroll
-            for (int j = 0; j < 4; ++j) { const u32x2 w = mr[64 * j]; mv[k][j] = (f32x4){bflo(w.x), bfhi(w.x), bflo(w.y), bfhi(w.y)}; }
-            if (XIN == 0) { const float* xr = m < MP ? a.x_prompt + (size_t)m * D : a.x_sample + (size_t)(m - MP) * D;
-#pragma unroll
-                for (int j = 0; j < 4; ++j) xv[k][j] = ((const f32x4*)xr + lane)[64 * j];
-            } else { const u32x2* xr = (const u32x2*)(XR + (size_t)m * D) + lane;
-#pragma unroll
-                for (int j = 0; j < 4; ++j) { const u32x2 w = xr[64 * j]; xv[k][j] = (f32x4){bflo(w.x), bfhi(w.x), bflo(w.y), bfhi(w.y)}; } }
-        }
-#pragma unroll
         for (int k = 0; k < 2; ++k)
 #pragma unroll
-            for (int j = 0; j < 4; ++j) s[k] += (mv[k][j].x * mv[k][j].x + mv[k][j].y * mv[k][j].y) + (mv[k][j].z * mv[k][j].z + mv[k][j].w * mv[k][j].w);
+            for (int j = 0; j < 4; ++j) { const u32x2 w = cur.m[k][j]; mv[k][j] = (f32x4){bflo(w.x), bfhi(w.x), bflo(w.y), bfhi(w.y)};
+                if (XIN == 0) xv[k][j] = cur.xf[k][j]; else { const u32x2 x = cur.xb[k][j]; xv[k][j] = (f32x4){bflo(x.x), bfhi(x.x), bflo(x.y), bfhi(x.y)}; }
+                s[k] += (mv[k][j].x * mv[k][j].x + mv[k][j].y * mv[k][j].y) + (mv[k][j].z * mv[k][j].z + mv[k][j].w * mv[k][j].w); }
         float inv[2], s2[2] = {0.f, 0.f};
 #pragma unroll
         for (int k = 0; k < 2; ++k) inv[k] = 1.0f / sqrtf(wave_sum(s[k]) * (1.f / D) + EPS);
@@ -376,10 +415,20 @@
 __device__ __forceinline__ int crow(int i, int h) { return (i & 3) + 8 * (i >> 2) + 4 * h; }
 typedef short v4i16_t __attribute__((ext_vector_type(4)));
 __device__ __forceinline__ s16x4 vtr(const LAS unsigned char* p) { return __builtin_bit_cast(s16x4, __builtin_amdgcn_ds_read_tr16_b64_v4i16((LAS v4i16_t*)p)); }
-struct Item { const bf16_t* q; const bf16_t* kc; const bf16_t* vc; const bf16_t* kn; const bf16_t* vn; bf16_t* o; float* kso; float* vso; int nc, kt0, kt1, qpos0, head; };
+struct Item { const bf16_t* q; const bf16_t* kc; const bf16_t* vc; const bf16_t* kn; const bf16_t* vn; bf16_t* o; float* kso; float* vso; const float* kcf; const float* vcf; int nc, kt0, kt1, qpos0, head; };
 
 __device__ __forceinline__ void load_tile(const Item& it, int kt, int lane, bf16x8 (&kf)[4], u32x4 (&vr)[4]) {
     const int r = lane & 31, h = lane >> 5;
+    if (it.kcf && kt < it.nc) {
+        const float* kp = it.kcf + (size_t)kt * 32 * 1024 + (size_t)r * 1024 + 8 * h; const float* vp = it.vcf + (size_t)kt * 32 * 1024 + (size_t)(lane >> 3) * 1024 + (lane & 7) * 8;
+#pragma unroll
+        for (int s = 0; s < 4; ++s) { const f32x4 a = *(const f32x4*)(kp + 16 * s), b = *(const f32x4*)(kp + 16 * s + 4);
+            u32x4 w; w.x = pk2(a.x, a.y); w.y = pk2(a.z, a.w); w.z = pk2(b.x, b.y); w.w = pk2(b.z, b.w); kf[s] = __builtin_bit_cast(bf16x8, w); }
+#pragma unroll
+        for (int i = 0; i < 4; ++i) { const f32x4 a = *(const f32x4*)(vp + (size_t)8 * i * 1024), b = *(const f32x4*)(vp + (size_t)8 * i * 1024 + 4);
+            u32x4 w; w.x = pk2(a.x, a.y); w.y = pk2(a.z, a.w); w.z = pk2(b.x, b.y); w.w = pk2(b.z, b.w); vr[i] = w; }
+        return;
+    }
     const bf16_t* kp = kt < it.nc ? it.kc + (size_t)kt * 32 * 1024 : it.kn + (size_t)(kt - it.nc) * 32 * 1024;
     const bf16_t* vp = kt < it.nc ? it.vc + (size_t)kt * 32 * 1024 : it.vn + (size_t)(kt - it.nc) * 32 * 1024;
 #pragma unroll
@@ -667,22 +716,21 @@
     extern __shared__ __attribute__((aligned(16))) unsigned char lds_raw[];
     cg::grid_group grid = cg::this_grid();
     LAS unsigned char* lds = (LAS unsigned char*)lds_raw;
-    const int tid = threadIdx.x, lane = tid & 63, wave = __builtin_amdgcn_readfirstlane(tid >> 6);
+    int tid = threadIdx.x, lane = tid & 63; const int wave = __builtin_amdgcn_readfirstlane(tid >> 6);
     const int G = gridDim.x, gw = blockIdx.x * NWAVES + wave, NGW = G * NWAVES;
     unsigned char* ws = a.ws;
-    bf16_t* Win_t = (bf16_t*)(ws + WS_WIN); bf16_t* Wout_t = (bf16_t*)(ws + WS_WOUT);
-    bf16_t* Wgu_t0 = (bf16_t*)(ws + WS_WGU0); bf16_t* Wgu_t1 = (bf16_t*)(ws + WS_WGU1);
-    bf16_t* Wd_t0 = (bf16_t*)(ws + WS_WD0); bf16_t* Wd_t1 = (bf16_t*)(ws + WS_WD1);
-    bf16_t* Wqkv_t = (bf16_t*)(ws + WS_WQKV); bf16_t* Wo_t = (bf16_t*)(ws + WS_WO);
-    bf16_t* KC = (bf16_t*)(ws + WS_KC); bf16_t* VC = (bf16_t*)(ws + WS_VC);
-    bf16_t* XN = (bf16_t*)(ws + WS_XN); bf16_t* BA = (bf16_t*)(ws + WS_A); bf16_t* BB = (bf16_t*)(ws + WS_B); bf16_t* BC = (bf16_t*)(ws + WS_C);
-    bf16_t* MO = (bf16_t*)(ws + WS_MO); bf16_t* OB = (bf16_t*)(ws + WS_O); bf16_t* HB = BA; bf16_t* XR = (bf16_t*)(ws + WS_XR);
-    float* Y = a.out + O_Y;
-    unsigned* qctr = (unsigned*)(ws + WS_CTL);
+    bf16_t *Win_t, *Wout_t, *Wgu_t0, *Wgu_t1, *Wd_t0, *Wd_t1, *Wqkv_t, *Wo_t, *XN, *BA, *BB, *BC, *MO, *OB, *HB, *XR; float *Y, *PART; unsigned* qctr;
+#define DERIVE() do { unsigned char* w_ = a.ws; asm volatile("" : "+s"(w_)); \
+        Win_t = (bf16_t*)(w_ + WS_WIN); Wout_t = (bf16_t*)(w_ + WS_WOUT); Wgu_t0 = (bf16_t*)(w_ + WS_WGU0); Wgu_t1 = (bf16_t*)(w_ + WS_WGU1); \
+        Wd_t0 = (bf16_t*)(w_ + WS_WD0); Wd_t1 = (bf16_t*)(w_ + WS_WD1); Wqkv_t = (bf16_t*)(w_ + WS_WQKV); Wo_t = (bf16_t*)(w_ + WS_WO); \
+        XN = (bf16_t*)(w_ + WS_XN); BA = (bf16_t*)(w_ + WS_A); BB = (bf16_t*)(w_ + WS_B); BC = (bf16_t*)(w_ + WS_C); MO = (bf16_t*)(w_ + WS_MO); OB = (bf16_t*)(w_ + WS_O); HB = BA; \
+        XR = (bf16_t*)(w_ + WS_XR); Y = a.out + O_Y; PART = (float*)(w_ + WS_PART); qctr = (unsigned*)(w_ + WS_CTL); } while (0)
+    DERIVE(); tid = threadIdx.x; asm volatile("" : "+v"(tid)); lane = tid & 63;
     { volatile LAS unsigned* st0 = (volatile LAS unsigned*)(lds + MISC_OFF); if (tid < 16) st0[tid] = 0u; }
     __syncthreads();
     XcdBarrier bar = xcd_barrier_post((unsigned*)(ws + WS_CTL) + CW_BAR, (volatile LAS unsigned*)(lds + MISC_OFF) + 8);
 
+    DERIVE(); tid = threadIdx.x; asm volatile("" : "+v"(tid)); lane = tid & 63;
     {
         LAS float* scr = (LAS float*)(lds + wave * 16384);
         constexpr int I_IN = 16 * 96, I_OUT = 16 * 32, I_GU = 16 * 176, I_D = 44 * 32;
@@ -698,21 +746,14 @@
             if (r < I_IN) { transpose_item<0>(a.attn_w_qkv, D, 3 * D, Wqkv_t, scr, r, lane); continue; } r -= I_IN;
             transpose_item<0>(a.attn_w_o, D, D, Wo_t, scr, r, lane);
         }
-        {
-            const size_t n8 = (size_t)DB * CROWS * D / 8; const size_t gt = (size_t)blockIdx.x * (NWAVES * 64) + tid, NT = (size_t)G * NWAVES * 64;
-            for (size_t i = gt; i < 2 * n8; i += NT) {
-                const float* src = i < n8 ? a.cache_k + i * 8 : a.cache_v + (i - n8) * 8; bf16_t* dst = i < n8 ? KC + i * 8 : VC + (i - n8) * 8;
-                const f32x4 v0 = *(const f32x4*)src, v1 = *(const f32x4*)(src + 4);
-                u32x4 w; w.x = pk2(v0.x, v0.y); w.y = pk2(v0.z, v0.w); w.z = pk2(v1.x, v1.y); w.w = pk2(v1.z, v1.w);
-                *(u32x4*)dst = w;
-            }
-        }
         for (int m = gw; m < M; m += NGW) { const float* xr = m < MP ? a.x_prompt + (size_t)m * D : a.x_sample + (size_t)(m - MP) * D; norm_row(xr, a.norm_mix_pre, XN + (size_t)m * D, lane); }
     }
     grid.sync();
-    { pg8::Gemm g{XN, Win_t, M, 3 * D, D}; pg8::StaticOrder S; S.init(M, 3 * D, G, (int)blockIdx.x); pg8::EpiConvIn E{BA, BB};
+    DERIVE(); tid = threadIdx.x; asm volatile("" : "+v"(tid)); lane = tid & 63;
+    { pg8::Gemm g{XN, Win_t, M, 3 * D, D, D}; pg8::StaticOrder S; S.init(M, 3 * D, G, (int)blockIdx.x); pg8::EpiConvIn E{BA, BB};
       pg8::gemm_phase<pg8::EpiConvIn, pg8::StaticOrder, true, true>(lds, g, S, E); }
     xcd_barrier(bar);
+    DERIVE(); tid = threadIdx.x; asm volatile("" : "+v"(tid)); lane = tid & 63;
     {
         const f32x4* wp = (const f32x4*)a.conv_kernel + lane;
         f32x4 w0[4], w1[4], w2[4];
@@ -757,23 +798,34 @@
         }
     }
     xcd_barrier(bar);
-    { pg8::Gemm g{BC, Wout_t, M, D, D}; pg8::StaticOrder S; S.init(M, D, G, (int)blockIdx.x); pg8::EpiBf16<0> E{MO, D, nullptr, 0, 0, 1.f};
+    DERIVE(); tid = threadIdx.x; asm volatile("" : "+v"(tid)); lane = tid & 63;
+    { pg8::Gemm g{BC, Wout_t, MP, D, D, D}; pg8::StaticOrder S; S.init(MP, D, G, (int)blockIdx.x); pg8::EpiBf16<0> E{MO, D, nullptr, 0, 0, 1.f};
       pg8::gemm_phase<pg8::EpiBf16<0>, pg8::StaticOrder, true, true>(lds, g, S, E); }
-    xcd_barrier(bar);
-    res_pass<0, 0>(a, MO, XR, XN, Y, a.norm_mix_post, a.norm_ffn_pre, gw, NGW, lane);
-    xcd_barrier(bar);
-    { pg8::Gemm g{XN, Wgu_t0, M, 2 * DFF, D}; pg8::StaticOrder S; S.init(M, 2 * DFF, G, (int)blockIdx.x); pg8::EpiSwiGLU E{HB};
+    { constexpr int KS = D / 4; pg8::Gemm g{BC, Wout_t, M, D, KS, D}; pg8::TailOrder S{4, KS * 2, G, (int)blockIdx.x}; pg8::EpiPartF32 E{PART, KS * 2};
+      pg8::gemm_phase<pg8::EpiPartF32, pg8::TailOrder, true, true>(lds, g, S, E); }
+    xcd_barrier(bar);
+    DERIVE(); tid = threadIdx.x; asm volatile("" : "+v"(tid)); lane = tid & 63;
+    res_pass<0, 0>(a, MO, XR, XN, Y, a.norm_mix_post, a.norm_ffn_pre, PART, 4, gw, NGW, lane);
+    xcd_barrier(bar);
+    DERIVE(); tid = threadIdx.x; asm volatile("" : "+v"(tid)); lane = tid & 63;
+    { pg8::Gemm g{XN, Wgu_t0, M, 2 * DFF, D, D}; pg8::StaticOrder S; S.init(M, 2 * DFF, G, (int)blockIdx.x); pg8::EpiSwiGLU E{HB};
       pg8::gemm_phase<pg8::EpiSwiGLU, pg8::StaticOrder, true, true>(lds, g, S, E); }
     xcd_barrier(bar);
-    { pg8::Gemm g{HB, Wd_t0, M, D, DFF}; pg8::StaticOrder S; S.init(M, D, G, (int)blockIdx.x); pg8::EpiBf16<0> E{MO, D, nullptr, 0, 0, 1.f};
+    DERIVE(); tid = threadIdx.x; asm volatile("" : "+v"(tid)); lane = tid & 63;
+    { pg8::Gemm g{HB, Wd_t0, MP, D, DFF, DFF}; pg8::StaticOrder S; S.init(MP, D, G, (int)blockIdx.x); pg8::EpiBf16<0> E{MO, D, nullptr, 0, 0, 1.f};
       pg8::gemm_phase<pg8::EpiBf16<0>, pg8::StaticOrder, true, true>(lds, g, S, E); }
-    xcd_barrier(bar);
-    res_pass<1, 0>(a, MO, XR, XN, Y, a.norm_ffn_post, a.norm_mix_pre + D, gw, NGW, lane);
-    xcd_barrier(bar);
-    { pg8::Gemm g{XN, Wqkv_t, M, 3 * D, D}; pg8::StaticOrder S; S.init(M, 3 * D, G, (int)blockIdx.x);
+    { constexpr int KS = DFF / 11; pg8::Gemm g{HB, Wd_t0, M, D, KS, DFF}; pg8::TailOrder S{11, KS * 2, G, (int)blockIdx.x}; pg8::EpiPartF32 E{PART, KS * 2};
+      pg8::gemm_phase<pg8::EpiPartF32, pg8::TailOrder, true, true>(lds, g, S, E); }
+    xcd_barrier(bar);
+    DERIVE(); tid = threadIdx.x; asm volatile("" : "+v"(tid)); lane = tid & 63;
+    res_pass<1, 0>(a, MO, XR, XN, Y, a.norm_ffn_post, a.norm_mix_pre + D, PART, 11, gw, NGW, lane);
+    xcd_barrier(bar);
+    DERIVE(); tid = threadIdx.x; asm volatile("" : "+v"(tid)); lane = tid & 63;
+    { pg8::Gemm g{XN, Wqkv_t, M, 3 * D, D, D}; pg8::StaticOrder S; S.init(M, 3 * D, G, (int)blockIdx.x);
       pg8::EpiBf16<0> E{BA, D, nullptr, D, (size_t)(WS_B - WS_A) / 2, QSCALE};
       pg8::gemm_phase<pg8::EpiBf16<0>, pg8::StaticOrder, true, true>(lds, g, S, E); }
     xcd_barrier(bar);
+    DERIVE(); tid = threadIdx.x; asm volatile("" : "+v"(tid)); lane = tid & 63;
     {
         constexpr int NGS1 = (DB * NH) / 8, NPU1 = NB * NH * 8, NGS = NGS1 * REP_SAMPLE, NPU = NPU1 * REP_PROMPT;
         LAS unsigned char* vlds = lds + wave * 4096; LAS float* tabw = (LAS float*)(lds + 32768 + wave * 1088);
@@ -790,7 +842,7 @@
                 const int si = (wi % NGS1) * 8 + wave, b = si >> 4, hh = si & 15;
                 const size_t rb = (size_t)MP + (size_t)b * DS;
                 it.q = BA + rb * D + hh * HD; it.o = OB + rb * D + hh * HD;
-                it.kc = KC + (size_t)b * CROWS * D + hh * HD; it.vc = VC + (size_t)b * CROWS * D + hh * HD; it.kn = BB + rb * D + hh * HD; it.vn = BC + rb * D + hh * HD; it.nc = CROWS / 32;
+                it.kc = nullptr; it.vc = nullptr; it.kcf = a.cache_k + (size_t)b * CROWS * D + hh * HD; it.vcf = a.cache_v + (size_t)b * CROWS * D + hh * HD; it.kn = BB + rb * D + hh * HD; it.vn = BC + rb * D + hh * HD; it.nc = CROWS / 32;
                 it.kt0 = 0; it.kt1 = CROWS / 32 + 1; it.qpos0 = CROWS; it.head = hh;
                 it.kso = (wi < NGS1) ? a.out + O_KS + (size_t)b * DS * D + hh * HD : nullptr; it.vso = a.out + O_VS + (size_t)b * DS * D + hh * HD;
                 att::attn_item(it, vlds, tabw, a.attn_rel_bias, lane);
@@ -805,18 +857,27 @@
         }
     }
     xcd_barrier(bar);
-    { pg8::Gemm g{OB, Wo_t, M, D, D}; pg8::StaticOrder S; S.init(M, D, G, (int)blockIdx.x); pg8::EpiBf16<0> E{MO, D, nullptr, 0, 0, 1.f};
+    DERIVE(); tid = threadIdx.x; asm volatile("" : "+v"(tid)); lane = tid & 63;
+    { pg8::Gemm g{OB, Wo_t, MP, D, D, D}; pg8::StaticOrder S; S.init(MP, D, G, (int)blockIdx.x); pg8::EpiBf16<0> E{MO, D, nullptr, 0, 0, 1.f};
       pg8::gemm_phase<pg8::EpiBf16<0>, pg8::StaticOrder, true, true>(lds, g, S, E); }
-    xcd_barrier(bar);
-    res_pass<1, 0>(a, MO, XR, XN, Y, a.norm_mix_post + D, a.norm_ffn_pre + D, gw, NGW, lane);
-    xcd_barrier(bar);
-    { pg8::Gemm g{XN, Wgu_t1, M, 2 * DFF, D}; pg8::StaticOrder S; S.init(M, 2 * DFF, G, (int)blockIdx.x); pg8::EpiSwiGLU E{HB};
+    { constexpr int KS = D / 4; pg8::Gemm g{OB, Wo_t, M, D, KS, D}; pg8::TailOrder S{4, KS * 2, G, (int)blockIdx.x}; pg8::EpiPartF32 E{PART, KS * 2};
+      pg8::gemm_phase<pg8::EpiPartF32, pg8::TailOrder, true, true>(lds, g, S, E); }
+    xcd_barrier(bar);
+    DERIVE(); tid = threadIdx.x; asm volatile("" : "+v"(tid)); lane = tid & 63;
+    res_pass<1, 0>(a, MO, XR, XN, Y, a.norm_mix_post + D, a.norm_ffn_pre + D, PART, 4, gw, NGW, lane);
+    xcd_barrier(bar);
+    DERIVE(); tid = threadIdx.x; asm volatile("" : "+v"(tid)); lane = tid & 63;
+    { pg8::Gemm g{XN, Wgu_t1, M, 2 * DFF, D, D}; pg8::StaticOrder S; S.init(M, 2 * DFF, G, (int)blockIdx.x); pg8::EpiSwiGLU E{HB};
       pg8::gemm_phase<pg8::EpiSwiGLU, pg8::StaticOrder, true, true>(lds, g, S, E); }
     xcd_barrier(bar);
-    { pg8::Gemm g{HB, Wd_t1, M, D, DFF}; pg8::StaticOrder S; S.init(M, D, G, (int)blockIdx.x); pg8::EpiBf16<0> E{MO, D, nullptr, 0, 0, 1.f};
+    DERIVE(); tid = threadIdx.x; asm volatile("" : "+v"(tid)); lane = tid & 63;
+    { pg8::Gemm g{HB, Wd_t1, MP, D, DFF, DFF}; pg8::StaticOrder S; S.init(MP, D, G, (int)blockIdx.x); pg8::EpiBf16<0> E{MO, D, nullptr, 0, 0, 1.f};
       pg8::gemm_phase<pg8::EpiBf16<0>, pg8::StaticOrder, true, true>(lds, g, S, E); }
-    xcd_barrier(bar);
-    res_pass<1, 1>(a, MO, XR, XN, Y, a.norm_ffn_post + D, nullptr, gw, NGW, lane);
+    { constexpr int KS = DFF / 11; pg8::Gemm g{HB, Wd_t1, M, D, KS, DFF}; pg8::TailOrder S{11, KS * 2, G, (int)blockIdx.x}; pg8::EpiPartF32 E{PART, KS * 2};
+      pg8::gemm_phase<pg8::EpiPartF32, pg8::TailOrder, true, true>(lds, g, S, E); }
+    xcd_barrier(bar);
+    DERIVE(); tid = threadIdx.x; asm volatile("" : "+v"(tid)); lane = tid & 63;
+    res_pass<1, 1>(a, MO, XR, XN, Y, a.norm_ffn_post + D, nullptr, PART, 11, gw, NGW, lane);
 }
 
 extern "C" void kernel_launch(void* const* d_in, const int* in_sizes, int n_in, void* d_out, int out_size, void* d_ws, size_t ws_size, hipStream_t stream) {
```

After: 4.159 ms. No clear change (-0.8%).
